# Optimization experiments

Hardware: AMD Instinct MI355X
Metric: run time of the kernel (lower is better)

Reference implementation:

```python
"""Bidirectional hybrid encoder trunk: DEPTH parallel-branch residual layers plus a final RMSNorm.

Each layer: h = RMSNorm(x); ONE combined input projection of h whose columns are split among
  branch A: HGRN2 gated linear recurrence with state expansion (8 heads, 128x128 state per head),
            one forward and one backward chunkwise scan with separate forget gates and lower bounds,
            summed, per-head RMSNorm, times a SiLU gate path;
  branch B: chunked spatial gating unit (gMLP), u * (W_s v + b) with a full (bidirectional) 128x128
            position-mixing matrix per channel group over chunks of 128 positions, times a SiLU gate path;
  two per-channel sigmoid merge gates computed from h.
Branches are projected to D_MODEL, merged as sigmoid(g_A)*P_A(y_A) + sigmoid(g_B)*P_B(y_B), passed
through ONE output projection and added to the residual stream.

Input  x: (BATCH, SEQ, D_MODEL) float32.  Output: (BATCH, SEQ, D_MODEL).
"""
import jax, jax.numpy as jnp
from jax import lax

D_MODEL = 1024
BATCH = 8
SEQ = 4096
DEPTH = 4

HGRN_KDIM = 128
HGRN_VDIM = 128
HGRN_HEADS = D_MODEL // HGRN_KDIM
HGRN_WIDTH = HGRN_HEADS * HGRN_KDIM
GLA_CHUNK = 64
SG_CHUNK = 128
SG_GROUP_CH = 128
SG_GROUPS = D_MODEL // SG_GROUP_CH
SG_WIDTH = SG_GROUPS * SG_GROUP_CH
IN_SPLITS = (HGRN_WIDTH, HGRN_WIDTH, HGRN_WIDTH, HGRN_WIDTH, HGRN_WIDTH,
             SG_WIDTH, SG_WIDTH, SG_WIDTH, D_MODEL, D_MODEL)
IN_WIDTH = 5 * HGRN_WIDTH + 3 * SG_WIDTH + 2 * D_MODEL
RMS_EPS = 1e-6
LN_EPS = 1e-5
LB_FLOOR = 1e-20


def _rmsnorm(x, w, eps=RMS_EPS):
    xf = x.astype(jnp.float32)
    y = xf * lax.rsqrt(jnp.mean(xf * xf, axis=-1, keepdims=True) + eps)
    return (y * w.astype(jnp.float32)).astype(x.dtype)


def _layernorm(x, w, b, eps=LN_EPS):
    xf = x.astype(jnp.float32)
    mu = jnp.mean(xf, axis=-1, keepdims=True)
    var = jnp.mean(jnp.square(xf - mu), axis=-1, keepdims=True)
    y = (xf - mu) * lax.rsqrt(var + eps)
    return (y * w.astype(jnp.float32) + b.astype(jnp.float32)).astype(x.dtype)


def _gla_chunked(q, k, v, log_f):
    """S_t = diag(f_t) S_{t-1} + k_t v_t^T ; o_t = S_t^T q_t, chunkwise.
    q, k, log_f: (B, H, S, dk); v: (B, H, S, dv); returns (B, H, S, dv)."""
    b, h, s, dk = q.shape
    dv = v.shape[-1]
    n = s // GLA_CHUNK

    def to_chunks(t):
        return jnp.moveaxis(t.reshape(b, h, n, GLA_CHUNK, t.shape[-1]), 2, 0)

    qc, kc, vc = to_chunks(q), to_chunks(k), to_chunks(v)
    gc = jnp.cumsum(to_chunks(log_f), axis=-2)
    mask = jnp.tril(jnp.ones((GLA_CHUNK, GLA_CHUNK), dtype=bool))[:, :, None]

    def step(state, xs):
        qb, kb, vb, gb = xs
        diff = gb[..., :, None, :] - gb[..., None, :, :]
        decay = jnp.where(mask, jnp.exp(jnp.where(mask, diff, 0.0)), 0.0)
        attn = jnp.einsum('bhtd,bhsd,bhtsd->bhts', qb, kb, decay)
        o = jnp.einsum('bhts,bhsv->bhtv', attn, vb)
        o = o + jnp.einsum('bhtd,bhdv->bhtv', qb * jnp.exp(gb), state)
        g_last = gb[..., -1:, :]
        k_dec = kb * jnp.exp(g_last - gb)
        state = state * jnp.exp(g_last[..., 0, :])[..., None] + jnp.einsum('bhsd,bhsv->bhdv', k_dec, vb)
        return state, o

    state0 = jnp.zeros((b, h, dk, dv), jnp.float32)
    _, outs = lax.scan(step, state0, (qc, kc, vc, gc))
    return jnp.moveaxis(outs, 0, 2).reshape(b, h, s, dv)


def _hgrn2_forget(f_raw, lb):
    """f = lb + (1 - lb) * sigmoid(z); returns (k = 1 - f, log f) in float32."""
    z = f_raw.astype(jnp.float32)
    k = (1.0 - lb) * jax.nn.sigmoid(-z)
    log_f = jnp.logaddexp(jnp.log(jnp.maximum(lb, LB_FLOOR)),
                          jnp.log1p(-lb) + jax.nn.log_sigmoid(z))
    return k, log_f


def _hgrn2_branch(q_raw, ffwd_raw, fbwd_raw, i_raw, g_raw, lb_fwd, lb_bwd, gnorm_w):
    """Bidirectional HGRN2 with output group norm and SiLU gate. Inputs (B,S,HGRN_WIDTH)."""
    b, s, _ = q_raw.shape

    def heads(t):
        return t.reshape(b, s, HGRN_HEADS, -1).transpose(0, 2, 1, 3).astype(jnp.float32)

    def flip(t):
        return jnp.flip(t, axis=2)

    q = heads(jax.nn.silu(q_raw)) * (HGRN_KDIM ** -0.5)
    v = heads(i_raw)
    k_f, g_f = _hgrn2_forget(ffwd_raw, lb_fwd)
    k_b, g_b = _hgrn2_forget(fbwd_raw, lb_bwd)
    o_fwd = _gla_chunked(q, heads(k_f), v, heads(g_f))
    o_bwd = flip(_gla_chunked(flip(q), flip(heads(k_b)), flip(v), flip(heads(g_b))))
    o = (o_fwd + o_bwd).transpose(0, 2, 1, 3)
    o = _rmsnorm(o, gnorm_w).reshape(b, s, HGRN_HEADS * HGRN_VDIM)
    return (o * jax.nn.silu(g_raw.astype(jnp.float32))).astype(q_raw.dtype)


def _spatial_gating_branch(u_raw, v_raw, g_raw, ln_w, ln_b, w_s, b_s):
    """gMLP spatial gating over chunks of SG_CHUNK positions, per channel group, with SiLU gate."""
    b, s, _ = u_raw.shape
    u = jax.nn.gelu(u_raw)
    v = _layernorm(jax.nn.gelu(v_raw), ln_w, ln_b)
    vc = v.reshape(b, s // SG_CHUNK, SG_CHUNK, SG_GROUPS, SG_GROUP_CH)
    mixed = jnp.einsum('gts,bnsgc->bntgc', w_s, vc) + b_s.T[None, None, :, :, None]
    return u * mixed.reshape(b, s, SG_WIDTH) * jax.nn.silu(g_raw)


def setup_inputs(seed: int = 0) -> dict:
    key = jax.random.key(seed)
    ks = jax.random.split(key, 16)
    f32 = jnp.float32
    x = jax.random.normal(ks[0], (BATCH, SEQ, D_MODEL), f32)
    norm_w = 1.0 + 0.05 * jax.random.normal(ks[1], (DEPTH, D_MODEL), f32)
    w_in = jax.random.normal(ks[2], (DEPTH, D_MODEL, IN_WIDTH), f32) * D_MODEL ** -0.5
    lower_bounds = 0.1 * jax.random.normal(ks[3], (DEPTH, 2, HGRN_WIDTH), f32)
    gnorm_w = 1.0 + 0.05 * jax.random.normal(ks[4], (DEPTH, HGRN_VDIM), f32)
    ln_w = 1.0 + 0.05 * jax.random.normal(ks[5], (DEPTH, SG_WIDTH), f32)
    ln_b = 0.02 * jax.random.normal(ks[6], (DEPTH, SG_WIDTH), f32)
    w_s = jax.random.normal(ks[7], (DEPTH, SG_GROUPS, SG_CHUNK, SG_CHUNK), f32) * SG_CHUNK ** -0.5
    b_s = 1.0 + 0.1 * jax.random.normal(ks[8], (DEPTH, SG_GROUPS, SG_CHUNK), f32)
    w_proj_a = jax.random.normal(ks[9], (DEPTH, HGRN_WIDTH, D_MODEL), f32) * HGRN_WIDTH ** -0.5
    w_proj_b = jax.random.normal(ks[10], (DEPTH, SG_WIDTH, D_MODEL), f32) * SG_WIDTH ** -0.5
    w_out = jax.random.normal(ks[11], (DEPTH, D_MODEL, D_MODEL), f32) * D_MODEL ** -0.5
    final_norm_w = 1.0 + 0.05 * jax.random.normal(ks[12], (D_MODEL,), f32)
    return {"x": x, "norm_w": norm_w, "w_in": w_in, "lower_bounds": lower_bounds,
            "gnorm_w": gnorm_w, "ln_w": ln_w, "ln_b": ln_b, "w_s": w_s, "b_s": b_s,
            "w_proj_a": w_proj_a, "w_proj_b": w_proj_b, "w_out": w_out,
            "final_norm_w": final_norm_w}


def reference(x, norm_w, w_in, lower_bounds, gnorm_w, ln_w, ln_b, w_s, b_s,
              w_proj_a, w_proj_b, w_out, final_norm_w):
    lb = jax.nn.softmax(lower_bounds.astype(jnp.float32), axis=0)
    lb = jnp.cumsum(lb, axis=0) - lb[0]
    split_points = []
    acc = 0
    for size in IN_SPLITS[:-1]:
        acc += size
        split_points.append(acc)
    for layer in range(DEPTH):
        h = _rmsnorm(x, norm_w[layer])
        proj = jnp.einsum('bsd,de->bse', h, w_in[layer])
        (q_raw, ffwd_raw, fbwd_raw, i_raw, ga_raw,
         u_raw, v_raw, gb_raw, ma_raw, mb_raw) = jnp.split(proj, split_points, axis=-1)
        y_a = _hgrn2_branch(q_raw, ffwd_raw, fbwd_raw, i_raw, ga_raw,
                            lb[layer, 0], lb[layer, 1], gnorm_w[layer])
        y_b = _spatial_gating_branch(u_raw, v_raw, gb_raw, ln_w[layer], ln_b[layer],
                                     w_s[layer], b_s[layer])
        merged = (jax.nn.sigmoid(ma_raw) * jnp.einsum('bsw,wd->bsd', y_a, w_proj_a[layer])
                  + jax.nn.sigmoid(mb_raw) * jnp.einsum('bsw,wd->bsd', y_b, w_proj_b[layer]))
        x = x + jnp.einsum('bsd,de->bse', merged, w_out[layer])
    return _rmsnorm(x, final_norm_w)
```

## Files before the change

### kernel.hip

```cpp
#include <hip/hip_runtime.h>
#include <hip/hip_cooperative_groups.h>
#include <cstdio>
namespace cg = cooperative_groups;

#define LAS __attribute__((address_space(3)))
#define DI __device__ __forceinline__
typedef unsigned short bf16_t;
typedef short bf16x8 __attribute__((ext_vector_type(8)));
typedef float f32x4 __attribute__((ext_vector_type(4)));
typedef float f32x2 __attribute__((ext_vector_type(2)));
typedef float f32x16 __attribute__((ext_vector_type(16)));
typedef unsigned u32x4 __attribute__((ext_vector_type(4)));
typedef unsigned u32x2 __attribute__((ext_vector_type(2)));
typedef __bf16 bf16v2 __attribute__((ext_vector_type(2)));

constexpr int D = 1024, SEQ = 4096, MH = 16384, M_ALL = 32768, DEPTH = 4, NIN = 10240;
constexpr int LDS_BYTES = 147456;
constexpr float LOG2E = 1.4426950408889634f;
constexpr size_t ARR = (size_t)MH * D;

constexpr size_t WS_WIN = 1ull << 20;
constexpr size_t WS_WA = WS_WIN + (size_t)DEPTH * NIN * D * 2;
constexpr size_t WS_WB = WS_WA + (size_t)DEPTH * D * D * 2;
constexpr size_t WS_WO = WS_WB + (size_t)DEPTH * D * D * 2;
constexpr size_t WS_H = WS_WO + (size_t)DEPTH * D * D * 2;
constexpr size_t WS_OUT9 = WS_H + (size_t)M_ALL * D * 2;
constexpr size_t WS_OF = WS_OUT9 + 9 * ARR * 2;
constexpr size_t WS_OB = WS_OF + ARR * 2;
constexpr size_t WS_END = WS_OB + ARR * 2;

DI unsigned pk2(float lo, float hi) { f32x2 v = {lo, hi}; bf16v2 r = __builtin_convertvector(v, bf16v2); return __builtin_bit_cast(unsigned, r); }
DI float bflo(unsigned w) { return __uint_as_float(w << 16); }
DI float bfhi(unsigned w) { return __uint_as_float(w & 0xffff0000u); }
DI float fexp2(float x) { return __builtin_amdgcn_exp2f(x); }
DI float frcp(float x) { return __builtin_amdgcn_rcpf(x); }
DI float sigmoidf_(float x) { return frcp(1.0f + fexp2(-x * LOG2E)); }
DI float siluf_(float x) { return x * sigmoidf_(x); }
DI float geluf_(float x) { const float t = x + 0.044715f * x * x * x; return x * frcp(1.0f + fexp2(-2.3022082f * t)); }
DI float wave_sum(float v) {
#pragma unroll
    for (int o = 1; o < 64; o <<= 1) v += __shfl_xor(v, o);
    return v;
}
#define LDS_WAIT() asm volatile("s_waitcnt lgkmcnt(0)" ::: "memory")
DI int opaque_tid() { int t = threadIdx.x; asm volatile("" : "+v"(t)); return t; }


#define XB_TMO      128
#define XB_XCNT(j)  (256  + 64 * (j))
#define XB_XSUB(j)  (1280 + 64 * (j))
#define XB_XGEN(j)  (2304 + 64 * (j))
#define XB_TOP      3328
#define XB_TOPGEN   3392
#define XCD_BAR_WORDS 3456
#define XB_SPIN_CAP (1u << 18)
DI unsigned xb_ld(unsigned* p)              { return __hip_atomic_load(p, __ATOMIC_RELAXED, __HIP_MEMORY_SCOPE_AGENT); }
DI unsigned xb_add(unsigned* p, unsigned v) { return __hip_atomic_fetch_add(p, v, __ATOMIC_RELAXED, __HIP_MEMORY_SCOPE_AGENT); }
DI unsigned xb_xcc_id() { return (unsigned)__builtin_amdgcn_s_getreg((3 << 11) | 20) & 0xFu; }
#define XB_SPIN(cond, bar) do { unsigned _sp = 0; while (cond) { __builtin_amdgcn_s_sleep(1); \
    if ((++_sp & 255u) == 0u) { if (xb_ld(&(bar)[XB_TMO])) break; if (_sp > XB_SPIN_CAP) { atomicAdd(&(bar)[XB_TMO], 1u); break; } } } } while (0)
struct XcdBarrier { unsigned* bar; unsigned x; volatile LAS unsigned* st; };
DI XcdBarrier xcd_barrier_post(unsigned* bar, volatile LAS unsigned* st) {
    XcdBarrier b; b.bar = bar; b.x = xb_xcc_id(); b.st = st;
    if (threadIdx.x == 0) (void)xb_add(&bar[XB_XCNT(b.x)], 1u);
    return b;
}
DI void xcd_barrier_complete(unsigned* bar, unsigned x, unsigned& nloc, unsigned& nx) {
    const unsigned G = gridDim.x * gridDim.y * gridDim.z;
    unsigned sum, cnt, mine, sp = 0u;
    for (;;) {
        sum = 0u; cnt = 0u; mine = 0u;
#pragma unroll
        for (unsigned j = 0; j < 16; ++j) { const unsigned c = xb_ld(&bar[XB_XCNT(j)]); sum += c; cnt += (c > 0u) ? 1u : 0u; mine = (j == x) ? c : mine; }
        if (sum == G) break;
        __builtin_amdgcn_s_sleep(1);
        if ((++sp & 255u) == 0u) { if (xb_ld(&bar[XB_TMO])) break; if (sp > XB_SPIN_CAP) { atomicAdd(&bar[XB_TMO], 1u); break; } }
    }
    nloc = mine > 0u ? mine : 1u; nx = cnt > 0u ? cnt : 1u;
}
DI void xcd_barrier(const XcdBarrier& b) {
    asm volatile("s_waitcnt vmcnt(0)" ::: "memory");
    __syncthreads();
    if (threadIdx.x == 0) {
        unsigned* bar = b.bar;
        __builtin_amdgcn_s_waitcnt(0);
        unsigned nloc = b.st[0], nx = b.st[1];
        if (nloc == 0u) { xcd_barrier_complete(bar, b.x, nloc, nx); b.st[0] = nloc; b.st[1] = nx; }
        const unsigned old = xb_add(&bar[XB_XSUB(b.x)], 1u);
        const unsigned gen = old / nloc;
        if (old + 1u == (gen + 1u) * nloc) {
            __builtin_amdgcn_fence(__ATOMIC_RELEASE, "agent");
            asm volatile("s_waitcnt vmcnt(0)" ::: "memory");
            const unsigned og = xb_add(&bar[XB_TOP], 1u);
            const unsigned tg = og / nx;
            if (og + 1u == (tg + 1u) * nx) xb_add(&bar[XB_TOPGEN], 1u);
            else XB_SPIN(xb_ld(&bar[XB_TOPGEN]) == tg, bar);
            __builtin_amdgcn_fence(__ATOMIC_ACQUIRE, "agent");
            xb_add(&bar[XB_XGEN(b.x)], 1u);
            asm volatile("s_waitcnt vmcnt(0)" ::: "memory");
        } else {
            XB_SPIN(xb_ld(&bar[XB_XGEN(b.x)]) == gen, bar);
            __builtin_amdgcn_fence(__ATOMIC_ACQUIRE, "agent");
            asm volatile("s_waitcnt vmcnt(0)" ::: "memory");
        }
    }
    __syncthreads();
}

namespace pg8 {
constexpr int BM = 256, BK = 64, HALF = 128, HTB = HALF * BK * 2, STAGE_BYTES = 8 * HTB, NXCD = 8, WGM = 8;
DI int lds_byte(int r, int c) { const int st = (r >> 4) * 2 + (c >> 5), rr = r & 15, cc = c & 31, ob = rr * 64 + cc * 2; return st * 1024 + (ob ^ (((ob >> 9) & 1) << 5)); }
DI void stage_rc(int b, int& R, int& C) { const int st = b / 1024, sb = b % 1024, swz = sb ^ (((sb >> 9) & 1) << 5); R = (st >> 1) * 16 + swz / 64; C = (st & 1) * 32 + (swz % 64) / 2; }
DI int perm32(int rho) { const int n = rho >> 4, i = rho & 15; return 8 * (i >> 2) + 4 * n + (i & 3); }

struct Unit { int pm, pn, sel; };
struct Gemm { const bf16_t* A0; const bf16_t* A1; const bf16_t* B0; const bf16_t* B1; int K; };
struct Order {
    int nM, nN, nwg, G, c, dual;
    DI void init(int M, int N, int G_, int c_, int dual_) { nM = M / BM; nN = N / BM; nwg = nM * nN; G = G_; c = c_; dual = dual_; }
    DI bool next(int i, Unit& u) const {
        const int ti = dual ? (i >> 1) : i; u.sel = dual ? (i & 1) : 0;
        const long L = (long)ti * G + c; if (L >= nwg) return false;
        int wgid = (int)L; { const int q = nwg / NXCD, r = nwg % NXCD, xcd = wgid % NXCD, off = wgid / NXCD; wgid = (xcd < r ? xcd * (q + 1) : r * (q + 1) + (xcd - r) * q) + off; }
        const int nig = WGM * nN, gid = wgid / nig, fm = gid * WGM, gsz = (nM - fm) < WGM ? (nM - fm) : WGM;
        u.pm = fm + ((wgid % nig) % gsz); u.pn = (wgid % nig) / gsz; return true;
    }
};

template <class Epi>
DI void gemm_phase(LAS unsigned char* lds, const Gemm g, const Order& S, const Epi& E) {
    const int tid = opaque_tid(), wid = __builtin_amdgcn_readfirstlane(tid >> 6), lane = tid & 63, wr = wid >> 2, wc = wid & 3, fr = lane & 15, fq = lane >> 4;
    const int K = g.K, nt = K / BK;
    unsigned voffA[2], voffB[2];
#pragma unroll
    for (int i = 0; i < 2; ++i) { int R, C; stage_rc(tid * 16 + i * 8192, R, C); const int Rb = Epi::PERM ? ((R & ~31) + perm32(R & 31)) : R;
        voffA[i] = (unsigned)(R * K + C) * 2u; voffB[i] = (unsigned)(Rb * K + C) * 2u; }
    const size_t kstep = (size_t)(BK * 2);
    const size_t hstep = (size_t)HALF * K * 2;
    const size_t tstep = 2 * hstep;
    const unsigned ldsw = (unsigned)wid * 1024u;
    const int aoff = lds_byte(wr * 64 + fr, fq * 8), boff = lds_byte(wc * 32 + fr, fq * 8);
#define PG8_SA(b, h) (((b) * 2 + (h)) * HTB)
#define PG8_SB(b, h) ((4 + (b) * 2 + (h)) * HTB)
#define PG8_STAGE(bufoff, gbase, voff) do { _Pragma("unroll") for (int _i = 0; _i < 2; ++_i) \
        __builtin_amdgcn_global_load_lds((const unsigned*)((const char*)(gbase) + (voff)[_i]), (LAS unsigned*)(lds + (bufoff) + ldsw + _i * 8192), 16, 0, 0); } while (0)
#define PG8_LDA(dst, b, h) do { _Pragma("unroll") for (int m = 0; m < 4; ++m) _Pragma("unroll") for (int k = 0; k < 2; ++k) dst[m][k] = *(const LAS bf16x8*)(lds + PG8_SA(b, h) + aoff + m * 2048 + k * 1024); } while (0)
#define PG8_LDB(dst, b, h) do { _Pragma("unroll") for (int n = 0; n < 2; ++n) _Pragma("unroll") for (int k = 0; k < 2; ++k) dst[n][k] = *(const LAS bf16x8*)(lds + PG8_SB(b, h) + boff + n * 2048 + k * 1024); } while (0)
#define PG8_MMA(ai, bj, At, Bt) do { __builtin_amdgcn_s_setprio(1); _Pragma("unroll") for (int m = 0; m < 4; ++m) _Pragma("unroll") for (int n = 0; n < 2; ++n) _Pragma("unroll") for (int k = 0; k < 2; ++k) \
        acc[ai][bj][m][n] = __builtin_amdgcn_mfma_f32_16x16x32_bf16(Bt[n][k], At[m][k], acc[ai][bj][m][n], 0, 0, 0); __builtin_amdgcn_s_setprio(0); } while (0)
#define PG8_WAIT_V(n) asm volatile("s_waitcnt vmcnt(" #n ")" ::: "memory")
#define PG8_WAIT_L(n) asm volatile("s_waitcnt lgkmcnt(" #n ")" ::: "memory")
#define PG8_BAR __builtin_amdgcn_s_barrier()
#define PG8_SCHED __builtin_amdgcn_sched_barrier(0)
    Unit cur, nxt; int ui = 0;
    if (!S.next(0, cur)) return;
    f32x4 acc[2][2][4][2];
#pragma unroll
    for (int a = 0; a < 2; ++a)
#pragma unroll
        for (int b = 0; b < 2; ++b)
#pragma unroll
            for (int m = 0; m < 4; ++m)
#pragma unroll
                for (int n = 0; n < 2; ++n) acc[a][b][m][n] = (f32x4){0.f, 0.f, 0.f, 0.f};
    bf16x8 At[4][2], B0[2][2], B1[2][2];
    const char* cA = (const char*)(cur.sel ? g.A1 : g.A0) + (size_t)cur.pm * tstep; const char* cB = (const char*)(cur.sel ? g.B1 : g.B0) + (size_t)cur.pn * tstep;
    PG8_STAGE(PG8_SB(0, 0), cB, voffB); PG8_STAGE(PG8_SB(0, 1), cB + hstep, voffB); PG8_STAGE(PG8_SA(0, 0), cA, voffA); PG8_STAGE(PG8_SA(0, 1), cA + hstep, voffA);
    if (wr == 1) PG8_BAR;
    PG8_WAIT_V(2); PG8_BAR;
    PG8_STAGE(PG8_SB(1, 0), cB + kstep, voffB); PG8_STAGE(PG8_SA(1, 0), cA + kstep, voffA); PG8_STAGE(PG8_SB(1, 1), cB + hstep + kstep, voffB);
    PG8_WAIT_V(6); PG8_BAR;
    for (;;) {
        const bool has_next = S.next(ui + 1, nxt);
        const char* nA = has_next ? (const char*)(nxt.sel ? g.A1 : g.A0) + (size_t)nxt.pm * tstep : cA; const char* nB = has_next ? (const char*)(nxt.sel ? g.B1 : g.B0) + (size_t)nxt.pn * tstep : cB;
        for (int t = 0; t < nt; t += 2) {
            const bool last = (t == nt - 2);
            const char* a1 = cA + (size_t)(t + 1) * kstep;
            const char* a2 = last ? nA : cA + (size_t)(t + 2) * kstep; const char* b2 = last ? nB : cB + (size_t)(t + 2) * kstep;
            const char* a3 = a2 + kstep; const char* b3 = b2 + kstep;
            PG8_LDB(B0, 0, 0); PG8_LDB(B1, 0, 1); PG8_SCHED; PG8_LDA(At, 0, 0); PG8_STAGE(PG8_SA(1, 1), a1 + hstep, voffA);
            PG8_WAIT_V(8); PG8_WAIT_L(0); PG8_BAR; PG8_MMA(0, 0, At, B0); PG8_MMA(0, 1, At, B1); PG8_BAR; PG8_SCHED;
            PG8_LDA(At, 0, 1); PG8_STAGE(PG8_SB(0, 0), b2, voffB); PG8_STAGE(PG8_SB(0, 1), b2 + hstep, voffB); PG8_STAGE(PG8_SA(0, 0), a2, voffA);
            PG8_WAIT_V(8); PG8_WAIT_L(0); PG8_BAR; PG8_MMA(1, 0, At, B0); PG8_MMA(1, 1, At, B1); PG8_BAR; PG8_SCHED;
            PG8_LDB(B0, 1, 0); PG8_LDB(B1, 1, 1); PG8_SCHED; PG8_LDA(At, 1, 0); PG8_STAGE(PG8_SA(0, 1), a2 + hstep, voffA);
            PG8_WAIT_V(8); PG8_WAIT_L(0); PG8_BAR; PG8_MMA(0, 0, At, B0); PG8_MMA(0, 1, At, B1); PG8_BAR; PG8_SCHED;
            PG8_LDA(At, 1, 1); PG8_STAGE(PG8_SB(1, 0), b3, voffB); PG8_STAGE(PG8_SB(1, 1), b3 + hstep, voffB); PG8_STAGE(PG8_SA(1, 0), a3, voffA);
            PG8_WAIT_V(8); PG8_WAIT_L(0); PG8_BAR; PG8_MMA(1, 0, At, B0); PG8_MMA(1, 1, At, B1); PG8_BAR; PG8_SCHED;
        }
        if (wr == 0) PG8_BAR;
        E(acc, cur, wr, wc, fr, fq);
        if (!has_next) break;
#pragma unroll
        for (int a = 0; a < 2; ++a)
#pragma unroll
            for (int b = 0; b < 2; ++b)
#pragma unroll
                for (int m = 0; m < 4; ++m)
#pragma unroll
                    for (int n = 0; n < 2; ++n) acc[a][b][m][n] = (f32x4){0.f, 0.f, 0.f, 0.f};
        cur = nxt; cA = nA; cB = nB; ++ui;
        if (wr == 1) PG8_BAR;
    }
    PG8_WAIT_V(0);
    PG8_BAR;
#undef PG8_SA
#undef PG8_SB
#undef PG8_STAGE
#undef PG8_LDA
#undef PG8_LDB
#undef PG8_MMA
#undef PG8_WAIT_V
#undef PG8_WAIT_L
#undef PG8_BAR
#undef PG8_SCHED
}
}

template <int ACT> DI float act_fn(float x) {
    if (ACT == 0) return x;
    if (ACT == 1) return siluf_(x) * 0.08838834764831845f;
    if (ACT == 2) return siluf_(x);
    if (ACT == 3) return geluf_(x);
    return sigmoidf_(x);
}
template <int ACT> DI void store_act(const f32x4 (&acc)[2][2][4][2], bf16_t* base, int row0, int col0) {
#pragma unroll
    for (int ai = 0; ai < 2; ++ai)
#pragma unroll
        for (int m = 0; m < 4; ++m) { bf16_t* rowp = base + (size_t)(row0 + ai * 128 + m * 16) * D + col0;
#pragma unroll
            for (int bj = 0; bj < 2; ++bj) { const f32x4 v0 = acc[ai][bj][m][0], v1 = acc[ai][bj][m][1];
                u32x4 w; w.x = pk2(act_fn<ACT>(v0[0]), act_fn<ACT>(v0[1])); w.y = pk2(act_fn<ACT>(v0[2]), act_fn<ACT>(v0[3]));
                w.z = pk2(act_fn<ACT>(v1[0]), act_fn<ACT>(v1[1])); w.w = pk2(act_fn<ACT>(v1[2]), act_fn<ACT>(v1[3]));
                *(u32x4*)(rowp + bj * 128) = w; } }
}
struct EpiInProj {
    static constexpr bool PERM = true;
    bf16_t* out9;
    DI void operator()(const f32x4 (&acc)[2][2][4][2], const pg8::Unit& u, int wr, int wc, int fr, int fq) const {
        const int pn = u.pn, row0 = u.pm * 256 + wr * 64 + fr, cl = wc * 32 + 8 * fq;
        if (pn >= 20 && pn < 28) {
            bf16_t* base = out9 + 5 * ARR; const int col0 = 128 * (pn - 20) + cl;
#pragma unroll
            for (int ai = 0; ai < 2; ++ai)
#pragma unroll
                for (int m = 0; m < 4; ++m) { bf16_t* rowp = base + (size_t)(row0 + ai * 128 + m * 16) * D + col0;
                    const f32x4 u0 = acc[ai][0][m][0], u1 = acc[ai][0][m][1], g0 = acc[ai][1][m][0], g1 = acc[ai][1][m][1];
                    u32x4 w; w.x = pk2(geluf_(u0[0]) * siluf_(g0[0]), geluf_(u0[1]) * siluf_(g0[1])); w.y = pk2(geluf_(u0[2]) * siluf_(g0[2]), geluf_(u0[3]) * siluf_(g0[3]));
                    w.z = pk2(geluf_(u1[0]) * siluf_(g1[0]), geluf_(u1[1]) * siluf_(g1[1])); w.w = pk2(geluf_(u1[2]) * siluf_(g1[2]), geluf_(u1[3]) * siluf_(g1[3]));
                    *(u32x4*)rowp = w; }
            return;
        }
        int idx, ct;
        if (pn < 20) { idx = pn >> 2; ct = pn & 3; } else if (pn < 32) { idx = 6; ct = pn - 28; } else { idx = 7 + ((pn - 32) >> 2); ct = (pn - 32) & 3; }
        bf16_t* base = out9 + (size_t)idx * ARR; const int col0 = 256 * ct + cl;
        if (idx == 0) store_act<1>(acc, base, row0, col0);
        else if (idx <= 3) store_act<0>(acc, base, row0, col0);
        else if (idx == 4) store_act<2>(acc, base, row0, col0);
        else if (idx == 6) store_act<3>(acc, base, row0, col0);
        else store_act<4>(acc, base, row0, col0);
    }
};
struct EpiProjAB {
    static constexpr bool PERM = true;
    const bf16_t* SMA; const bf16_t* SMB; bf16_t* MG;
    DI void operator()(const f32x4 (&acc)[2][2][4][2], const pg8::Unit& u, int wr, int wc, int fr, int fq) const {
        const int row0 = u.pm * 256 + wr * 64 + fr, col0 = u.pn * 256 + wc * 32 + 8 * fq;
        const bf16_t* gate = u.sel ? SMB : SMA;
#pragma unroll
        for (int ai = 0; ai < 2; ++ai)
#pragma unroll
            for (int m = 0; m < 4; ++m) { const size_t off = (size_t)(row0 + ai * 128 + m * 16) * D + col0;
#pragma unroll
                for (int bj = 0; bj < 2; ++bj) { const f32x4 v0 = acc[ai][bj][m][0], v1 = acc[ai][bj][m][1];
                    const u32x4 gw = *(const u32x4*)(gate + off + bj * 128);
                    float o[8] = {v0[0] * bflo(gw.x), v0[1] * bfhi(gw.x), v0[2] * bflo(gw.y), v0[3] * bfhi(gw.y), v1[0] * bflo(gw.z), v1[1] * bfhi(gw.z), v1[2] * bflo(gw.w), v1[3] * bfhi(gw.w)};
                    if (u.sel) { const u32x4 tw = *(const u32x4*)(MG + off + bj * 128);
                        o[0] += bflo(tw.x); o[1] += bfhi(tw.x); o[2] += bflo(tw.y); o[3] += bfhi(tw.y); o[4] += bflo(tw.z); o[5] += bfhi(tw.z); o[6] += bflo(tw.w); o[7] += bfhi(tw.w); }
                    u32x4 w; w.x = pk2(o[0], o[1]); w.y = pk2(o[2], o[3]); w.z = pk2(o[4], o[5]); w.w = pk2(o[6], o[7]);
                    *(u32x4*)(MG + off + bj * 128) = w; }
                asm volatile("" ::: "memory"); }
    }
};
struct EpiResid {
    static constexpr bool PERM = false;
    const float* xin; float* out;
    DI void operator()(const f32x4 (&acc)[2][2][4][2], const pg8::Unit& u, int wr, int wc, int fr, int fq) const {
        const int row0 = u.pm * 256 + wr * 64 + fr, col0 = u.pn * 256 + wc * 32 + 4 * fq;
#pragma unroll
        for (int ai = 0; ai < 2; ++ai)
#pragma unroll
            for (int m = 0; m < 4; ++m) { const size_t off = (size_t)(row0 + ai * 128 + m * 16) * D + col0;
#pragma unroll
                for (int bj = 0; bj < 2; ++bj)
#pragma unroll
                    for (int n = 0; n < 2; ++n) { const f32x4 xv = *(const f32x4*)(xin + off + bj * 128 + n * 16); *(f32x4*)(out + off + bj * 128 + n * 16) = xv + acc[ai][bj][m][n]; }
                asm volatile("" ::: "memory"); }
    }
};

DI int src_col(int nv) {
    if (nv < 5120) return nv;
    if (nv < 7168) { const int t = (nv - 5120) >> 8, w = (nv - 5120) & 255; return w < 128 ? 5120 + 128 * t + w : 7168 + 128 * t + (w - 128); }
    if (nv < 8192) return 6144 + (nv - 7168);
    return nv;
}
DI void transpose_item(const float* W, int N, bf16_t* WT, int k0, int nsrc0, int nvirt0, LAS float* scr, int lane) {
#pragma unroll 8
    for (int i = 0; i < 32; ++i) { const int kk = 2 * i + (lane >> 5); scr[kk * 33 + (lane & 31)] = W[(size_t)(k0 + kk) * N + nsrc0 + (lane & 31)]; }
    LDS_WAIT();
    const int c = lane & 7;
#pragma unroll
    for (int j = 0; j < 4; ++j) { const int n = (lane >> 3) + 8 * j; const LAS float* s = scr + (8 * c) * 33 + n;
        u32x4 o; o.x = pk2(s[0 * 33], s[1 * 33]); o.y = pk2(s[2 * 33], s[3 * 33]); o.z = pk2(s[4 * 33], s[5 * 33]); o.w = pk2(s[6 * 33], s[7 * 33]);
        *(u32x4*)(WT + (size_t)(nvirt0 + n) * D + k0 + 8 * c) = o; }
    LDS_WAIT();
}
DI void phase_prep(LAS unsigned char* lds, const float* w_in, const float* wa, const float* wb, const float* wo, unsigned char* ws, int G) {
    const int tid_ = opaque_tid(); const int lane = tid_ & 63, wave = __builtin_amdgcn_readfirstlane(tid_ >> 6);
    LAS float* scr = (LAS float*)(lds + wave * 16384);
    const int gw = blockIdx.x * 8 + wave, NGW = G * 8;
    constexpr int I_IN = 16 * 320, I_P = 16 * 32, PER_L = I_IN + 3 * I_P;
    for (int it = gw; it < DEPTH * PER_L; it += NGW) {
        const int l = it / PER_L; int r = it % PER_L;
        if (r < I_IN) { const int kb = r / 320, nb = r % 320; transpose_item(w_in + (size_t)l * D * NIN, NIN, (bf16_t*)(ws + WS_WIN) + (size_t)l * NIN * D, 64 * kb, src_col(32 * nb), 32 * nb, scr, lane); continue; }
        r -= I_IN; const int which = r / I_P; r %= I_P; const int kb = r / 32, nb = r % 32;
        const float* W = (which == 0 ? wa : which == 1 ? wb : wo) + (size_t)l * D * D;
        bf16_t* WT = (bf16_t*)(ws + (which == 0 ? WS_WA : which == 1 ? WS_WB : WS_WO)) + (size_t)l * D * D;
        transpose_item(W, D, WT, 64 * kb, 32 * nb, 32 * nb, scr, lane);
    }
}
DI void phase_rms_bf16(const float* x, const float* w, bf16_t* h, int nrows, int G) {
    const int tid_ = opaque_tid(); const int lane = tid_ & 63, wave = __builtin_amdgcn_readfirstlane(tid_ >> 6);
    const int gw = blockIdx.x * 8 + wave, NGW = G * 8;
    f32x4 wv[4];
#pragma unroll
    for (int j = 0; j < 4; ++j) wv[j] = ((const f32x4*)w)[lane + 64 * j];
    for (int m = gw; m < nrows; m += NGW) {
        const f32x4* xr = (const f32x4*)(x + (size_t)m * D) + lane; f32x4 v[4]; float s = 0.f;
#pragma unroll
        for (int j = 0; j < 4; ++j) { v[j] = xr[64 * j]; s += (v[j].x * v[j].x + v[j].y * v[j].y) + (v[j].z * v[j].z + v[j].w * v[j].w); }
        const float rstd = rsqrtf(wave_sum(s) * (1.0f / D) + 1e-6f);
        u32x2* o8 = (u32x2*)(h + (size_t)m * D) + lane;
#pragma unroll
        for (int j = 0; j < 4; ++j) { u32x2 o; o.x = pk2(v[j].x * rstd * wv[j].x, v[j].y * rstd * wv[j].y); o.y = pk2(v[j].z * rstd * wv[j].z, v[j].w * rstd * wv[j].w); o8[64 * j] = o; }
    }
}
DI void phase_final(float* x, const float* w, int nrows, int G) {
    const int tid_ = opaque_tid(); const int lane = tid_ & 63, wave = __builtin_amdgcn_readfirstlane(tid_ >> 6);
    const int gw = blockIdx.x * 8 + wave, NGW = G * 8;
    f32x4 wv[4];
#pragma unroll
    for (int j = 0; j < 4; ++j) wv[j] = ((const f32x4*)w)[lane + 64 * j];
    for (int m = gw; m < nrows; m += NGW) {
        f32x4* xr = (f32x4*)(x + (size_t)m * D) + lane; f32x4 v[4]; float s = 0.f;
#pragma unroll
        for (int j = 0; j < 4; ++j) { v[j] = xr[64 * j]; s += (v[j].x * v[j].x + v[j].y * v[j].y) + (v[j].z * v[j].z + v[j].w * v[j].w); }
        const float rstd = rsqrtf(wave_sum(s) * (1.0f / D) + 1e-6f);
#pragma unroll
        for (int j = 0; j < 4; ++j) xr[64 * j] = v[j] * rstd * wv[j];
    }
}
DI void phase_ya(const bf16_t* OF, const bf16_t* OB, const bf16_t* SGA, const float* gw_, bf16_t* YA, int G) {
    const int tid_ = opaque_tid(); const int lane = tid_ & 63, wave = __builtin_amdgcn_readfirstlane(tid_ >> 6);
    const int gw = blockIdx.x * 8 + wave, NGW = G * 8;
    f32x4 gv[4];
#pragma unroll
    for (int j = 0; j < 4; ++j) gv[j] = *(const f32x4*)(gw_ + ((16 * lane) & 127) + 4 * j);
    for (int m = gw; m < MH; m += NGW) {
        const size_t off = (size_t)m * D + 16 * lane;
        const u32x4 a0 = *(const u32x4*)(OF + off), a1 = *(const u32x4*)(OF + off + 8), b0 = *(const u32x4*)(OB + off), b1 = *(const u32x4*)(OB + off + 8);
        const u32x4 s0 = *(const u32x4*)(SGA + off), s1 = *(const u32x4*)(SGA + off + 8);
        const unsigned aw[8] = {a0.x, a0.y, a0.z, a0.w, a1.x, a1.y, a1.z, a1.w}, bw[8] = {b0.x, b0.y, b0.z, b0.w, b1.x, b1.y, b1.z, b1.w}, sw[8] = {s0.x, s0.y, s0.z, s0.w, s1.x, s1.y, s1.z, s1.w};
        float o[16]; float ss = 0.f;
#pragma unroll
        for (int w = 0; w < 8; ++w) { o[2 * w] = bflo(aw[w]) + bflo(bw[w]); o[2 * w + 1] = bfhi(aw[w]) + bfhi(bw[w]); ss += o[2 * w] * o[2 * w] + o[2 * w + 1] * o[2 * w + 1]; }
        ss += __shfl_xor(ss, 1); ss += __shfl_xor(ss, 2); ss += __shfl_xor(ss, 4);
        const float rstd = rsqrtf(ss * (1.0f / 128.0f) + 1e-6f);
        unsigned ow[8];
#pragma unroll
        for (int w = 0; w < 8; ++w) { const float g0 = gv[w >> 1][(2 * w) & 3], g1 = gv[w >> 1][(2 * w + 1) & 3];
            ow[w] = pk2(o[2 * w] * rstd * g0 * bflo(sw[w]), o[2 * w + 1] * rstd * g1 * bfhi(sw[w])); }
        *(u32x4*)(YA + off) = (u32x4){ow[0], ow[1], ow[2], ow[3]}; *(u32x4*)(YA + off + 8) = (u32x4){ow[4], ow[5], ow[6], ow[7]};
    }
}

#define MFMA32(a, b, c) __builtin_amdgcn_mfma_f32_32x32x16_bf16((a), (b), (c), 0, 0, 0)
DI void scan_item(LAS unsigned char* lds, const bf16_t* Q, const bf16_t* Z, const bf16_t* Iv, bf16_t* O, const float* lbraw, int layer, int b, int h, int dir, int dvq) {
    const int tid = opaque_tid(), lane = tid & 63, wave = __builtin_amdgcn_readfirstlane(tid >> 6);
    const int r = lane & 31, hh = lane >> 5, j = tid >> 3, cgp = tid & 7;
    LAS float* LF = (LAS float*)(lds); LAS float* GG = (LAS float*)(lds + 32768);
    LAS bf16_t* QS = (LAS bf16_t*)(lds + 65536);
    LAS bf16_t* KS = (LAS bf16_t*)(lds + 82944);
    LAS bf16_t* KT = (LAS bf16_t*)(lds + 100352);
    LAS bf16_t* VT = (LAS bf16_t*)(lds + 118784);
    LAS bf16_t* PS = (LAS bf16_t*)(lds + 123392);
    LAS bf16_t* ST = (LAS bf16_t*)(lds + 132608);
    LAS float* LBF = (LAS float*)(lds + 141312); LAS float* OML = LBF + 128;
    __syncthreads();
    if (tid < 128) {
        float v[4], mx = -1e30f;
#pragma unroll
        for (int l = 0; l < 4; ++l) { v[l] = lbraw[l * 2048 + tid]; mx = fmaxf(mx, v[l]); }
        float den = 0.f;
#pragma unroll
        for (int l = 0; l < 4; ++l) { v[l] = __expf(v[l] - mx); den += v[l]; }
        float lb = 0.f;
#pragma unroll
        for (int l = 1; l < 4; ++l) if (l <= layer) lb += v[l];
        lb = lb / den;
        LBF[tid] = fmaxf(lb, 1e-20f); OML[tid] = 1.0f - lb;
    }
    const size_t rowbase = (size_t)b * SEQ;
    const int coloff = h * 128 + 16 * cgp, vcol = h * 128 + dvq * 32 + 4 * cgp;
    u32x4 qv0, qv1, zv0, zv1; u32x2 vv;
    {
        const int c0 = dir ? 63 : 0; const size_t row = rowbase + c0 * 64 + (dir ? 63 - j : j);
        qv0 = *(const u32x4*)(Q + row * D + coloff); qv1 = *(const u32x4*)(Q + row * D + coloff + 8);
        zv0 = *(const u32x4*)(Z + row * D + coloff); zv1 = *(const u32x4*)(Z + row * D + coloff + 8);
        vv = *(const u32x2*)(Iv + row * D + vcol);
    }
    __syncthreads();
    f32x16 S;
#pragma unroll
    for (int i = 0; i < 16; ++i) S[i] = 0.f;
    for (int st = 0; st < 64; ++st) {
        const int c = dir ? 63 - st : st;
        float kk[16];
        {
            f32x4 lf4[4];
            const unsigned zw[8] = {zv0.x, zv0.y, zv0.z, zv0.w, zv1.x, zv1.y, zv1.z, zv1.w};
#pragma unroll
            for (int q4 = 0; q4 < 4; ++q4) {
                const f32x4 lb4 = *(const LAS f32x4*)(LBF + 16 * cgp + 4 * q4), om4 = *(const LAS f32x4*)(OML + 16 * cgp + 4 * q4);
#pragma unroll
                for (int e4 = 0; e4 < 4; ++e4) { const int idx = 4 * q4 + e4; const unsigned w = zw[idx >> 1];
                    float z = (idx & 1) ? bfhi(w) : bflo(w); z = fminf(fmaxf(z, -30.f), 30.f);
                    const float e = fexp2(-z * LOG2E), sg = frcp(1.0f + e);
                    const float f = lb4[e4] + om4[e4] * sg; kk[idx] = om4[e4] * e * sg; lf4[q4][e4] = __builtin_amdgcn_logf(f); }
                *(LAS f32x4*)(LF + j * 128 + 16 * cgp + 4 * q4) = lf4[q4];
            }
        }
        __syncthreads();
        {
            const int ch = tid & 127, qt = wave >> 1; float s = 0.f;
            for (int blk = 0; blk <= qt; ++blk) {
                float v[16];
#pragma unroll
                for (int i = 0; i < 16; ++i) v[i] = LF[(16 * blk + i) * 128 + ch];
#pragma unroll
                for (int i = 0; i < 16; ++i) { s += v[i]; v[i] = s; }
                if (blk == qt) {
#pragma unroll
                    for (int i = 0; i < 16; ++i) GG[(16 * blk + i) * 128 + ch] = v[i];
                }
            }
        }
        __syncthreads();
        {
            const unsigned qw[8] = {qv0.x, qv0.y, qv0.z, qv0.w, qv1.x, qv1.y, qv1.z, qv1.w};
            unsigned qo[8], ko[8];
#pragma unroll
            for (int q4 = 0; q4 < 4; ++q4) {
                const f32x4 g4 = *(const LAS f32x4*)(GG + j * 128 + 16 * cgp + 4 * q4), r4 = *(const LAS f32x4*)(GG + 31 * 128 + 16 * cgp + 4 * q4);
                float qt_[4], kt_[4];
#pragma unroll
                for (int e4 = 0; e4 < 4; ++e4) { const int idx = 4 * q4 + e4; const unsigned w = qw[idx >> 1]; const float qf = (idx & 1) ? bfhi(w) : bflo(w);
                    const float dq = g4[e4] - r4[e4];
                    qt_[e4] = qf * fexp2(fminf(dq, 100.f)); kt_[e4] = kk[idx] * fexp2(fminf(-dq, 100.f)); }
                qo[2 * q4] = pk2(qt_[0], qt_[1]); qo[2 * q4 + 1] = pk2(qt_[2], qt_[3]); ko[2 * q4] = pk2(kt_[0], kt_[1]); ko[2 * q4 + 1] = pk2(kt_[2], kt_[3]);
            }
            *(LAS u32x4*)(QS + j * 136 + 16 * cgp) = (u32x4){qo[0], qo[1], qo[2], qo[3]}; *(LAS u32x4*)(QS + j * 136 + 16 * cgp + 8) = (u32x4){qo[4], qo[5], qo[6], qo[7]};
            *(LAS u32x4*)(KS + j * 136 + 16 * cgp) = (u32x4){ko[0], ko[1], ko[2], ko[3]}; *(LAS u32x4*)(KS + j * 136 + 16 * cgp + 8) = (u32x4){ko[4], ko[5], ko[6], ko[7]};
#pragma unroll
            for (int w = 0; w < 8; ++w) { KT[(16 * cgp + 2 * w) * 72 + j] = (bf16_t)(ko[w] & 0xffffu); KT[(16 * cgp + 2 * w + 1) * 72 + j] = (bf16_t)(ko[w] >> 16); }
            VT[(4 * cgp + 0) * 72 + j] = (bf16_t)(vv.x & 0xffffu); VT[(4 * cgp + 1) * 72 + j] = (bf16_t)(vv.x >> 16);
            VT[(4 * cgp + 2) * 72 + j] = (bf16_t)(vv.y & 0xffffu); VT[(4 * cgp + 3) * 72 + j] = (bf16_t)(vv.y >> 16);
            if (st < 63) {
                const int cn = dir ? c - 1 : c + 1; const size_t row = rowbase + cn * 64 + (dir ? 63 - j : j);
                qv0 = *(const u32x4*)(Q + row * D + coloff); qv1 = *(const u32x4*)(Q + row * D + coloff + 8);
                zv0 = *(const u32x4*)(Z + row * D + coloff); zv1 = *(const u32x4*)(Z + row * D + coloff + 8);
                vv = *(const u32x2*)(Iv + row * D + vcol);
            }
        }
        __syncthreads();
        if (wave < 4) {
            const int d = 32 * wave + r;
            const float g31 = GG[31 * 128 + d], g63 = GG[63 * 128 + d];
            const float e1 = fexp2(g31), e2 = fexp2(g63 - g31);
#pragma unroll
            for (int i = 0; i < 16; ++i) { S[i] *= e1; }
#pragma unroll
            for (int i = 0; i < 16; i += 2) { const unsigned p = pk2(S[i], S[i + 1]); const int v0 = (i & 3) + 8 * (i >> 2) + 4 * hh;
                ST[v0 * 136 + d] = (bf16_t)(p & 0xffffu); ST[(v0 + 1) * 136 + d] = (bf16_t)(p >> 16); }
#pragma unroll
            for (int ks = 0; ks < 4; ++ks) { const bf16x8 a = *(const LAS bf16x8*)(VT + r * 72 + 16 * ks + 8 * hh), bb = *(const LAS bf16x8*)(KT + d * 72 + 16 * ks + 8 * hh); S = MFMA32(a, bb, S); }
#pragma unroll
            for (int i = 0; i < 16; ++i) S[i] *= e2;
        } else if (wave < 7) {
            const int tm = (wave == 6) ? 1 : 0, tn = (wave == 4) ? 0 : 1;
            f32x16 acc;
#pragma unroll
            for (int i = 0; i < 16; ++i) acc[i] = 0.f;
#pragma unroll
            for (int ks = 0; ks < 8; ++ks) { const bf16x8 a = *(const LAS bf16x8*)(KS + (32 * tm + r) * 136 + 16 * ks + 8 * hh), bb = *(const LAS bf16x8*)(QS + (32 * tn + r) * 136 + 16 * ks + 8 * hh); acc = MFMA32(a, bb, acc); }
            const int t = 32 * tn + r;
#pragma unroll
            for (int g = 0; g < 4; ++g) { const int s0 = 32 * tm + 8 * g + 4 * hh;
                const float p0 = (s0 + 0 <= t) ? acc[4 * g + 0] : 0.f, p1 = (s0 + 1 <= t) ? acc[4 * g + 1] : 0.f, p2 = (s0 + 2 <= t) ? acc[4 * g + 2] : 0.f, p3 = (s0 + 3 <= t) ? acc[4 * g + 3] : 0.f;
                *(LAS u32x2*)(PS + t * 72 + s0) = (u32x2){pk2(p0, p1), pk2(p2, p3)}; }
        }
        __syncthreads();
        if (wave == 4 || wave == 5) {
            const int tn = wave - 4;
            f32x16 acc;
#pragma unroll
            for (int i = 0; i < 16; ++i) acc[i] = 0.f;
#pragma unroll
            for (int ks = 0; ks < 4; ++ks) { if (ks < 2 * (tn + 1)) { const bf16x8 a = *(const LAS bf16x8*)(VT + r * 72 + 16 * ks + 8 * hh), bb = *(const LAS bf16x8*)(PS + (32 * tn + r) * 72 + 16 * ks + 8 * hh); acc = MFMA32(a, bb, acc); } }
#pragma unroll
            for (int ks = 0; ks < 8; ++ks) { const bf16x8 a = *(const LAS bf16x8*)(ST + r * 136 + 16 * ks + 8 * hh), bb = *(const LAS bf16x8*)(QS + (32 * tn + r) * 136 + 16 * ks + 8 * hh); acc = MFMA32(a, bb, acc); }
            const int jj = 32 * tn + r; const size_t row = rowbase + c * 64 + (dir ? 63 - jj : jj);
            bf16_t* op = O + row * D + h * 128 + dvq * 32 + 4 * hh;
#pragma unroll
            for (int g = 0; g < 4; ++g) *(u32x2*)(op + 8 * g) = (u32x2){pk2(acc[4 * g], acc[4 * g + 1]), pk2(acc[4 * g + 2], acc[4 * g + 3])};
        }
    }
}

DI void spatial_item(LAS unsigned char* lds, const bf16_t* GV, bf16_t* UG, const float* ln_w, const float* ln_b, const float* w_s, const float* b_s, int b, int n) {
    const int tid = opaque_tid(), lane = tid & 63, wave = __builtin_amdgcn_readfirstlane(tid >> 6);
    const int r = lane & 31, hh = lane >> 5;
    LAS f32x2* STAT = (LAS f32x2*)(lds);
    LAS bf16_t* VL = (LAS bf16_t*)(lds + 1024);
    LAS bf16_t* WS = (LAS bf16_t*)(lds + 1024 + 34816);
    const size_t rowbase = (size_t)b * SEQ + (size_t)n * 128;
    __syncthreads();
    for (int i = 0; i < 16; ++i) {
        const int s = wave * 16 + i; const bf16_t* p = GV + (rowbase + s) * D + 16 * lane;
        const u32x4 a0 = *(const u32x4*)p, a1 = *(const u32x4*)(p + 8);
        const unsigned aw[8] = {a0.x, a0.y, a0.z, a0.w, a1.x, a1.y, a1.z, a1.w};
        float s1 = 0.f, s2 = 0.f;
#pragma unroll
        for (int w = 0; w < 8; ++w) { const float x0 = bflo(aw[w]), x1 = bfhi(aw[w]); s1 += x0 + x1; s2 += x0 * x0 + x1 * x1; }
        s1 = wave_sum(s1); s2 = wave_sum(s2);
        const float mean = s1 * (1.0f / D), var = fmaxf(s2 * (1.0f / D) - mean * mean, 0.f);
        if (lane == 0) STAT[s] = (f32x2){mean, rsqrtf(var + 1e-5f)};
    }
    __syncthreads();
    for (int g = 0; g < 8; ++g) {
        {
            const int s = tid >> 2, cq = tid & 3; const f32x2 st = STAT[s];
            const bf16_t* p = GV + (rowbase + s) * D + 128 * g + 32 * cq;
#pragma unroll
            for (int q = 0; q < 4; ++q) { const u32x4 a = *(const u32x4*)(p + 8 * q); const unsigned aw[4] = {a.x, a.y, a.z, a.w};
                const f32x4 w0 = *(const f32x4*)(ln_w + 128 * g + 32 * cq + 8 * q), w1 = *(const f32x4*)(ln_w + 128 * g + 32 * cq + 8 * q + 4);
                const f32x4 c0 = *(const f32x4*)(ln_b + 128 * g + 32 * cq + 8 * q), c1 = *(const f32x4*)(ln_b + 128 * g + 32 * cq + 8 * q + 4);
                const float wv[8] = {w0.x, w0.y, w0.z, w0.w, w1.x, w1.y, w1.z, w1.w}, bv[8] = {c0.x, c0.y, c0.z, c0.w, c1.x, c1.y, c1.z, c1.w};
#pragma unroll
                for (int w = 0; w < 4; ++w) { const float y0 = (bflo(aw[w]) - st.x) * st.y * wv[2 * w] + bv[2 * w], y1 = (bfhi(aw[w]) - st.x) * st.y * wv[2 * w + 1] + bv[2 * w + 1];
                    const unsigned pk = pk2(y0, y1); const int c = 32 * cq + 8 * q + 2 * w;
                    VL[c * 136 + s] = (bf16_t)(pk & 0xffffu); VL[(c + 1) * 136 + s] = (bf16_t)(pk >> 16); } }
            const int t = tid >> 2, sq = tid & 3; const float* wp = w_s + ((size_t)g * 128 + t) * 128 + 32 * sq;
#pragma unroll
            for (int q = 0; q < 4; ++q) { const f32x4 x0 = *(const f32x4*)(wp + 8 * q), x1 = *(const f32x4*)(wp + 8 * q + 4);
                *(LAS u32x4*)(WS + t * 136 + 32 * sq + 8 * q) = (u32x4){pk2(x0.x, x0.y), pk2(x0.z, x0.w), pk2(x1.x, x1.y), pk2(x1.z, x1.w)}; }
        }
        __syncthreads();
        {
            const int cm = wave & 3;
#pragma unroll
            for (int tt = 0; tt < 2; ++tt) {
                const int tn = 2 * (wave >> 2) + tt;
                f32x16 acc;
#pragma unroll
                for (int i = 0; i < 16; ++i) acc[i] = 0.f;
#pragma unroll
                for (int ks = 0; ks < 8; ++ks) { const bf16x8 a = *(const LAS bf16x8*)(VL + (32 * cm + r) * 136 + 16 * ks + 8 * hh), bb = *(const LAS bf16x8*)(WS + (32 * tn + r) * 136 + 16 * ks + 8 * hh); acc = MFMA32(a, bb, acc); }
                const int t = 32 * tn + r; const float bias = b_s[g * 128 + t];
                bf16_t* up = UG + (rowbase + t) * D + 128 * g + 32 * cm + 4 * hh;
#pragma unroll
                for (int q = 0; q < 4; ++q) { const u32x2 uw = *(const u32x2*)(up + 8 * q);
                    *(u32x2*)(up + 8 * q) = (u32x2){pk2(bflo(uw.x) * (acc[4 * q] + bias), bfhi(uw.x) * (acc[4 * q + 1] + bias)), pk2(bflo(uw.y) * (acc[4 * q + 2] + bias), bfhi(uw.y) * (acc[4 * q + 3] + bias))}; }
            }
        }
        __syncthreads();
    }
}

struct Args { const float* in[13]; float* out; unsigned char* ws; int ph_lo, ph_hi; };
constexpr int NPH = 46;

__global__ void __launch_bounds__(512, 2) mega(Args a) {
    extern __shared__ __attribute__((aligned(16))) unsigned char shm[];
    LAS unsigned char* lds = (LAS unsigned char*)shm;
    cg::grid_group grid = cg::this_grid();
    const int G = gridDim.x, blk = blockIdx.x;
    unsigned char* ws = a.ws;
    const float* x0 = a.in[0];
    bf16_t* Hb = (bf16_t*)(ws + WS_H); bf16_t* out9 = (bf16_t*)(ws + WS_OUT9);
    bf16_t* Qb = out9, *ZFb = out9 + ARR, *ZBb = out9 + 2 * ARR, *Ib = out9 + 3 * ARR, *SGAb = out9 + 4 * ARR, *UGb = out9 + 5 * ARR, *GVb = out9 + 6 * ARR, *SMAb = out9 + 7 * ARR, *SMBb = out9 + 8 * ARR;
    bf16_t* OFb = (bf16_t*)(ws + WS_OF); bf16_t* OBb = (bf16_t*)(ws + WS_OB);
    bf16_t* MGb = Qb;
    volatile LAS unsigned* bst = (volatile LAS unsigned*)(lds + LDS_BYTES - 16);
    if (threadIdx.x < 4) bst[threadIdx.x] = 0u;
    if (blk == 0) for (int i = threadIdx.x; i < XCD_BAR_WORDS; i += 512) ((unsigned*)ws)[i] = 0u;
    __syncthreads();
    XcdBarrier xb; xb.bar = (unsigned*)ws; xb.x = 0; xb.st = bst;
    for (int ph = a.ph_lo; ph < a.ph_hi; ++ph) {
        if (ph == a.ph_lo + 1) { grid.sync(); xb = xcd_barrier_post((unsigned*)ws, bst); }
        else if (ph > a.ph_lo + 1) xcd_barrier(xb);
        if (ph == 0) { phase_prep(lds, a.in[2], a.in[9], a.in[10], a.in[11], ws, G); continue; }
        if (ph == NPH - 1) { phase_final(a.out, a.in[12], M_ALL, G); continue; }
        const int q = ph - 1, l = q / 11, rr = q % 11;
        const float* xin = (l == 0) ? x0 : a.out;
        if (rr == 0) { phase_rms_bf16(xin, a.in[1] + l * D, Hb, M_ALL, G); continue; }
        const int hf = (rr - 1) / 5, k = (rr - 1) % 5;
        bf16_t* Hh = Hb + (size_t)hf * ARR;
        if (k == 0) {
            pg8::Gemm g{Hh, Hh, (const bf16_t*)(ws + WS_WIN) + (size_t)l * NIN * D, (const bf16_t*)(ws + WS_WIN) + (size_t)l * NIN * D, D};
            pg8::Order S; S.init(MH, NIN, G, blk, 0);
            EpiInProj E{out9};
            pg8::gemm_phase<EpiInProj>(lds, g, S, E);
        } else if (k == 1) {
            for (int it = blk; it < 256; it += G) {
                const int xcd = it & 7, idx = it >> 3, grp = xcd * 8 + (idx >> 2), dvq = idx & 3;
                const int b = grp >> 4, h = (grp >> 1) & 7, dir = grp & 1;
                scan_item(lds, Qb, dir ? ZBb : ZFb, Ib, dir ? OBb : OFb, a.in[3] + dir * 1024 + h * 128, l, b, h, dir, dvq);
            }
            for (int it = blk; it < 128; it += G)
                spatial_item(lds, GVb, UGb, a.in[5] + l * D, a.in[6] + l * D, a.in[7] + (size_t)l * 8 * 128 * 128, a.in[8] + l * 8 * 128, it >> 5, it & 31);
        } else if (k == 2) {
            phase_ya(OFb, OBb, SGAb, a.in[4] + l * 128, Hh, G);
        } else if (k == 3) {
            pg8::Gemm g{Hh, UGb, (const bf16_t*)(ws + WS_WA) + (size_t)l * D * D, (const bf16_t*)(ws + WS_WB) + (size_t)l * D * D, D};
            pg8::Order S; S.init(MH, D, G, blk, 1);
            EpiProjAB E{SMAb, SMBb, MGb};
            pg8::gemm_phase<EpiProjAB>(lds, g, S, E);
        } else {
            pg8::Gemm g{MGb, MGb, (const bf16_t*)(ws + WS_WO) + (size_t)l * D * D, (const bf16_t*)(ws + WS_WO) + (size_t)l * D * D, D};
            pg8::Order S; S.init(MH, D, G, blk, 0);
            EpiResid E{xin + (size_t)hf * ARR, a.out + (size_t)hf * ARR};
            pg8::gemm_phase<EpiResid>(lds, g, S, E);
        }
    }
}

extern "C" void kernel_launch(void* const* d_in, const int* in_sizes, int n_in, void* d_out, int out_size, void* d_ws, size_t ws_size, hipStream_t stream) {
    static int grid = 0;
    if (grid == 0) {
        if (n_in != 13 || ws_size < WS_END) { fprintf(stderr, "kernel_launch: unexpected inputs (n_in %d, ws %zu, need %zu)\n", n_in, ws_size, (size_t)WS_END); grid = -1; return; }
        int dev = 0, cus = 0, per_cu = 0;
        hipGetDevice(&dev); hipDeviceGetAttribute(&cus, hipDeviceAttributeMultiprocessorCount, dev);
        if (hipFuncSetAttribute((const void*)mega, hipFuncAttributeMaxDynamicSharedMemorySize, LDS_BYTES) != hipSuccess) { fprintf(stderr, "kernel_launch: hipFuncSetAttribute failed\n"); grid = -1; return; }
        if (hipOccupancyMaxActiveBlocksPerMultiprocessor(&per_cu, (const void*)mega, 512, LDS_BYTES) != hipSuccess || per_cu < 1) { fprintf(stderr, "kernel_launch: occupancy query gave %d\n", per_cu); per_cu = 1; }
        (void)hipGetLastError();
        grid = cus * 1;
        fprintf(stderr, "kernel_launch: cus %d per_cu %d grid %d\n", cus, per_cu, grid);
    }
    if (grid < 0) return;
    Args a{};
    for (int i = 0; i < 13; ++i) a.in[i] = (const float*)d_in[i];
    a.out = (float*)d_out; a.ws = (unsigned char*)d_ws; a.ph_lo = 0; a.ph_hi = NPH;
    void* args[] = {&a};
    hipError_t e = hipLaunchCooperativeKernel((const void*)mega, dim3(grid), dim3(512), args, LDS_BYTES, stream);
    if (e != hipSuccess) fprintf(stderr, "kernel_launch: cooperative launch failed: %s (grid %d)\n", hipGetErrorString(e), grid);
}
```

Measured before the change: 7.380 ms.

## Split GLA scan into parallel intra-chunk, chunk-state scan, and output phases

The old design ran one sequential 64-step chunk scan per (batch, head, direction, dv-quarter) work item. That left only 256 items to spread over the CUs, and each one walked its chunks serially. The new code turns the scan into three phases: a parallel per-chunk phase that computes intra-chunk outputs and per-chunk state contributions into a workspace, a cross-chunk state recurrence phase, and a combine phase that also fuses the per-head RMSNorm and gate. LayerNorm statistics for the spatial branch get their own phase, and weight transposition is now done per layer into a single buffer instead of for all layers up front. The cost is extra workspace traffic for the per-chunk states and more grid barriers per layer.

```diff
diff --git a/kernel.hip b/kernel.hip
--- a/kernel.hip
+++ b/kernel.hip
@@ -20,14 +20,17 @@
 constexpr size_t ARR = (size_t)MH * D;
 
 constexpr size_t WS_WIN = 1ull << 20;
-constexpr size_t WS_WA = WS_WIN + (size_t)DEPTH * NIN * D * 2;
-constexpr size_t WS_WB = WS_WA + (size_t)DEPTH * D * D * 2;
-constexpr size_t WS_WO = WS_WB + (size_t)DEPTH * D * D * 2;
-constexpr size_t WS_H = WS_WO + (size_t)DEPTH * D * D * 2;
+constexpr size_t WS_WA = WS_WIN + (size_t)NIN * D * 2;
+constexpr size_t WS_WB = WS_WA + (size_t)D * D * 2;
+constexpr size_t WS_WO = WS_WB + (size_t)D * D * 2;
+constexpr size_t WS_H = WS_WO + (size_t)D * D * 2;
 constexpr size_t WS_OUT9 = WS_H + (size_t)M_ALL * D * 2;
 constexpr size_t WS_OF = WS_OUT9 + 9 * ARR * 2;
-constexpr size_t WS_OB = WS_OF + ARR * 2;
-constexpr size_t WS_END = WS_OB + ARR * 2;
+constexpr size_t WS_X = WS_OF + 2 * ARR * 2;
+constexpr size_t WS_AC = WS_X + (size_t)64 * 64 * 16384 * 2;
+constexpr size_t WS_ST = WS_AC + (size_t)64 * 64 * 128 * 4;
+constexpr size_t WS_LBT = WS_ST + (size_t)MH * 8;
+constexpr size_t WS_END = WS_LBT + 4096 * 4;
 
 DI unsigned pk2(float lo, float hi) { f32x2 v = {lo, hi}; bf16v2 r = __builtin_convertvector(v, bf16v2); return __builtin_bit_cast(unsigned, r); }
 DI float bflo(unsigned w) { return __uint_as_float(w << 16); }
@@ -321,12 +324,12 @@
     LAS float* scr = (LAS float*)(lds + wave * 16384);
     const int gw = blockIdx.x * 8 + wave, NGW = G * 8;
     constexpr int I_IN = 16 * 320, I_P = 16 * 32, PER_L = I_IN + 3 * I_P;
-    for (int it = gw; it < DEPTH * PER_L; it += NGW) {
-        const int l = it / PER_L; int r = it % PER_L;
-        if (r < I_IN) { const int kb = r / 320, nb = r % 320; transpose_item(w_in + (size_t)l * D * NIN, NIN, (bf16_t*)(ws + WS_WIN) + (size_t)l * NIN * D, 64 * kb, src_col(32 * nb), 32 * nb, scr, lane); continue; }
+    for (int it = gw; it < PER_L; it += NGW) {
+        int r = it;
+        if (r < I_IN) { const int kb = r / 320, nb = r % 320; transpose_item(w_in, NIN, (bf16_t*)(ws + WS_WIN), 64 * kb, src_col(32 * nb), 32 * nb, scr, lane); continue; }
         r -= I_IN; const int which = r / I_P; r %= I_P; const int kb = r / 32, nb = r % 32;
-        const float* W = (which == 0 ? wa : which == 1 ? wb : wo) + (size_t)l * D * D;
-        bf16_t* WT = (bf16_t*)(ws + (which == 0 ? WS_WA : which == 1 ? WS_WB : WS_WO)) + (size_t)l * D * D;
+        const float* W = (which == 0 ? wa : which == 1 ? wb : wo);
+        bf16_t* WT = (bf16_t*)(ws + (which == 0 ? WS_WA : which == 1 ? WS_WB : WS_WO));
         transpose_item(W, D, WT, 64 * kb, 32 * nb, 32 * nb, scr, lane);
     }
 }
@@ -361,183 +364,143 @@
         for (int j = 0; j < 4; ++j) xr[64 * j] = v[j] * rstd * wv[j];
     }
 }
-DI void phase_ya(const bf16_t* OF, const bf16_t* OB, const bf16_t* SGA, const float* gw_, bf16_t* YA, int G) {
+#define MFMA32(a, b, c) __builtin_amdgcn_mfma_f32_32x32x16_bf16((a), (b), (c), 0, 0, 0)
+struct S1Regs { u32x4 q0, q1, z0, z1, v0, v1; };
+DI void s1_load(S1Regs& R, const bf16_t* Q, const bf16_t* Z, const bf16_t* Iv, int it, int tid) {
+    const int c = it & 63, dir = (it >> 6) & 1, h = (it >> 7) & 7, b = it >> 10, j = tid >> 3, cg = tid & 7;
+    const size_t off = ((size_t)b * SEQ + c * 64 + (dir ? 63 - j : j)) * D + h * 128 + 16 * cg;
+    const bf16_t* zp = Z + (size_t)dir * ARR;
+    R.q0 = *(const u32x4*)(Q + off); R.q1 = *(const u32x4*)(Q + off + 8);
+    R.z0 = *(const u32x4*)(zp + off); R.z1 = *(const u32x4*)(zp + off + 8);
+    R.v0 = *(const u32x4*)(Iv + off); R.v1 = *(const u32x4*)(Iv + off + 8);
+}
+DI void phase_s1(LAS unsigned char* lds, const bf16_t* Q, bf16_t* Z, const bf16_t* Iv, bf16_t* O, bf16_t* X, float* AC, const float* LBT, int G) {
+    const int tid = opaque_tid(), lane = tid & 63, wave = __builtin_amdgcn_readfirstlane(tid >> 6);
+    const int r = lane & 31, hh = lane >> 5, j8 = tid >> 3, cg8 = tid & 7;
+    LAS bf16_t* TQ = (LAS bf16_t*)(lds);
+    LAS bf16_t* TV = (LAS bf16_t*)(lds + 17408);
+    LAS bf16_t* TZ = (LAS bf16_t*)(lds + 34816);
+    LAS bf16_t* QS = (LAS bf16_t*)(lds + 52224);
+    LAS bf16_t* KS = (LAS bf16_t*)(lds + 69632);
+    LAS bf16_t* KHT = (LAS bf16_t*)(lds + 87040);
+    LAS bf16_t* VT = (LAS bf16_t*)(lds + 105472);
+    LAS bf16_t* PS = (LAS bf16_t*)(lds + 123904);
+    LAS bf16_t* DS = TQ;
+    S1Regs R;
+    int it = blockIdx.x;
+    if (it < 4096) s1_load(R, Q, Z, Iv, it, tid);
+    __syncthreads();
+    for (; it < 4096; it += G) {
+        const int c = it & 63, dir = (it >> 6) & 1, h = (it >> 7) & 7, b = it >> 10, seq = (b * 8 + h) * 2 + dir;
+        const size_t rowbase = (size_t)b * SEQ + c * 64;
+        *(LAS u32x4*)(TQ + j8 * 136 + 16 * cg8) = R.q0; *(LAS u32x4*)(TQ + j8 * 136 + 16 * cg8 + 8) = R.q1;
+        *(LAS u32x4*)(TZ + j8 * 136 + 16 * cg8) = R.z0; *(LAS u32x4*)(TZ + j8 * 136 + 16 * cg8 + 8) = R.z1;
+        *(LAS u32x4*)(TV + j8 * 136 + 16 * cg8) = R.v0; *(LAS u32x4*)(TV + j8 * 136 + 16 * cg8 + 8) = R.v1;
+        if (it + G < 4096) s1_load(R, Q, Z, Iv, it + G, tid);
+        __syncthreads();
+        {
+            const float* lp = LBT + dir * 2048 + h * 128 + 16 * wave;
+            const u32x4 z0 = *(const LAS u32x4*)(TZ + lane * 136 + 16 * wave), z1 = *(const LAS u32x4*)(TZ + lane * 136 + 16 * wave + 8);
+            const u32x4 q0 = *(const LAS u32x4*)(TQ + lane * 136 + 16 * wave), q1 = *(const LAS u32x4*)(TQ + lane * 136 + 16 * wave + 8);
+            const u32x4 v0 = *(const LAS u32x4*)(TV + lane * 136 + 16 * wave), v1 = *(const LAS u32x4*)(TV + lane * 136 + 16 * wave + 8);
+            const unsigned zw[8] = {z0.x, z0.y, z0.z, z0.w, z1.x, z1.y, z1.z, z1.w};
+            const unsigned qw[8] = {q0.x, q0.y, q0.z, q0.w, q1.x, q1.y, q1.z, q1.w};
+            const unsigned vw[8] = {v0.x, v0.y, v0.z, v0.w, v1.x, v1.y, v1.z, v1.w};
+            float kk[16], gg[16];
+#pragma unroll
+            for (int i = 0; i < 16; ++i) { const unsigned w = zw[i >> 1]; float z = (i & 1) ? bfhi(w) : bflo(w); z = fminf(fmaxf(z, -30.f), 30.f);
+                const float e = fexp2(-z * LOG2E), sg = frcp(1.0f + e); const float om = lp[1024 + i];
+                kk[i] = om * e * sg; gg[i] = __builtin_amdgcn_logf(lp[i] + om * sg); }
+#pragma unroll
+            for (int off = 1; off < 64; off <<= 1) {
+#pragma unroll
+                for (int i = 0; i < 16; ++i) { const float t = __shfl_up(gg[i], off); gg[i] += (lane >= off) ? t : 0.f; }
+            }
+            unsigned qo[8], ko[8], kh[8], qh[8];
+            float a16[16];
+#pragma unroll
+            for (int w = 0; w < 8; ++w) {
+                float qt_[2], kt_[2], kh_[2], qh_[2];
+#pragma unroll
+                for (int e2 = 0; e2 < 2; ++e2) { const int i = 2 * w + e2; const float qf = e2 ? bfhi(qw[w]) : bflo(qw[w]);
+                    const float Rr = __int_as_float(__builtin_amdgcn_readlane(__float_as_int(gg[i]), 31)), G63 = __int_as_float(__builtin_amdgcn_readlane(__float_as_int(gg[i]), 63));
+                    const float dq = gg[i] - Rr;
+                    qt_[e2] = qf * fexp2(fminf(dq, 100.f)); kt_[e2] = kk[i] * fexp2(fminf(-dq, 100.f));
+                    a16[i] = fexp2(gg[i]); kh_[e2] = kk[i] * fexp2(G63 - gg[i]); qh_[e2] = qf * a16[i]; }
+                qo[w] = pk2(qt_[0], qt_[1]); ko[w] = pk2(kt_[0], kt_[1]); kh[w] = pk2(kh_[0], kh_[1]); qh[w] = pk2(qh_[0], qh_[1]);
+            }
+            *(LAS u32x4*)(QS + lane * 136 + 16 * wave) = (u32x4){qo[0], qo[1], qo[2], qo[3]}; *(LAS u32x4*)(QS + lane * 136 + 16 * wave + 8) = (u32x4){qo[4], qo[5], qo[6], qo[7]};
+            *(LAS u32x4*)(KS + lane * 136 + 16 * wave) = (u32x4){ko[0], ko[1], ko[2], ko[3]}; *(LAS u32x4*)(KS + lane * 136 + 16 * wave + 8) = (u32x4){ko[4], ko[5], ko[6], ko[7]};
+            *(LAS u32x4*)(TZ + lane * 136 + 16 * wave) = (u32x4){qh[0], qh[1], qh[2], qh[3]}; *(LAS u32x4*)(TZ + lane * 136 + 16 * wave + 8) = (u32x4){qh[4], qh[5], qh[6], qh[7]};
+#pragma unroll
+            for (int w = 0; w < 8; ++w) {
+                KHT[(16 * wave + 2 * w) * 72 + lane] = (bf16_t)(kh[w] & 0xffffu); KHT[(16 * wave + 2 * w + 1) * 72 + lane] = (bf16_t)(kh[w] >> 16);
+                VT[(16 * wave + 2 * w) * 72 + lane] = (bf16_t)(vw[w] & 0xffffu); VT[(16 * wave + 2 * w + 1) * 72 + lane] = (bf16_t)(vw[w] >> 16);
+            }
+            if (lane == 63) { float* ap = AC + ((size_t)seq * 64 + c) * 128 + 16 * wave;
+#pragma unroll
+                for (int q4 = 0; q4 < 4; ++q4) *(f32x4*)(ap + 4 * q4) = (f32x4){a16[4 * q4], a16[4 * q4 + 1], a16[4 * q4 + 2], a16[4 * q4 + 3]}; }
+        }
+        __syncthreads();
+        {
+            if (wave < 3) {
+                const int tm = (wave == 2) ? 1 : 0, tn = (wave == 0) ? 0 : 1;
+                f32x16 acc;
+#pragma unroll
+                for (int i = 0; i < 16; ++i) acc[i] = 0.f;
+#pragma unroll
+                for (int ks = 0; ks < 8; ++ks) { const bf16x8 a = *(const LAS bf16x8*)(KS + (32 * tm + r) * 136 + 16 * ks + 8 * hh), bb = *(const LAS bf16x8*)(QS + (32 * tn + r) * 136 + 16 * ks + 8 * hh); acc = MFMA32(a, bb, acc); }
+                const int t = 32 * tn + r;
+#pragma unroll
+                for (int g = 0; g < 4; ++g) { const int s0 = 32 * tm + 8 * g + 4 * hh;
+                    const float p0 = (s0 + 0 <= t) ? acc[4 * g + 0] : 0.f, p1 = (s0 + 1 <= t) ? acc[4 * g + 1] : 0.f, p2 = (s0 + 2 <= t) ? acc[4 * g + 2] : 0.f, p3 = (s0 + 3 <= t) ? acc[4 * g + 3] : 0.f;
+                    *(LAS u32x2*)(PS + t * 72 + s0) = (u32x2){pk2(p0, p1), pk2(p2, p3)}; }
+            }
+            const int nd = (wave < 3) ? 1 : ((wave < 6) ? 3 : 2);
+            for (int k = 0; k < nd; ++k) {
+                const int tile = (wave < 3) ? 13 + wave : (wave - 3) + 5 * k;
+                const int dt = tile >> 2, vt = tile & 3;
+                f32x16 acc;
+#pragma unroll
+                for (int i = 0; i < 16; ++i) acc[i] = 0.f;
+#pragma unroll
+                for (int ks = 0; ks < 4; ++ks) { const bf16x8 a = *(const LAS bf16x8*)(KHT + (32 * dt + r) * 72 + 16 * ks + 8 * hh), bb = *(const LAS bf16x8*)(VT + (32 * vt + r) * 72 + 16 * ks + 8 * hh); acc = MFMA32(a, bb, acc); }
+                LAS bf16_t* xp = DS + (32 * vt + r) * 136 + 32 * dt + 4 * hh;
+#pragma unroll
+                for (int g = 0; g < 4; ++g) *(LAS u32x2*)(xp + 8 * g) = (u32x2){pk2(acc[4 * g], acc[4 * g + 1]), pk2(acc[4 * g + 2], acc[4 * g + 3])};
+            }
+            {
+                bf16_t* zp = Z + (size_t)dir * ARR + (rowbase + (dir ? 63 - j8 : j8)) * D + h * 128 + 16 * cg8;
+                *(u32x4*)zp = *(const LAS u32x4*)(TZ + j8 * 136 + 16 * cg8); *(u32x4*)(zp + 8) = *(const LAS u32x4*)(TZ + j8 * 136 + 16 * cg8 + 8);
+            }
+        }
+        __syncthreads();
+        {
+            const int vt = wave & 3, tn = wave >> 2;
+            f32x16 acc;
+#pragma unroll
+            for (int i = 0; i < 16; ++i) acc[i] = 0.f;
+#pragma unroll
+            for (int ks = 0; ks < 4; ++ks) { if (ks < 2 * (tn + 1)) { const bf16x8 a = *(const LAS bf16x8*)(VT + (32 * vt + r) * 72 + 16 * ks + 8 * hh), bb = *(const LAS bf16x8*)(PS + (32 * tn + r) * 72 + 16 * ks + 8 * hh); acc = MFMA32(a, bb, acc); } }
+            LAS bf16_t* op = QS + (32 * tn + r) * 136 + 32 * vt + 4 * hh;
+#pragma unroll
+            for (int g = 0; g < 4; ++g) *(LAS u32x2*)(op + 8 * g) = (u32x2){pk2(acc[4 * g], acc[4 * g + 1]), pk2(acc[4 * g + 2], acc[4 * g + 3])};
+            bf16_t* xb = X + ((size_t)seq * 64 + c) * 16384;
+#pragma unroll
+            for (int k = 0; k < 4; ++k) { const int id = tid + 512 * k, v = id >> 4, sg = id & 15; *(u32x4*)(xb + v * 128 + 8 * sg) = *(const LAS u32x4*)(DS + v * 136 + 8 * sg); }
+        }
+        __syncthreads();
+        {
+            bf16_t* op = O + (size_t)dir * ARR + (rowbase + (dir ? 63 - j8 : j8)) * D + h * 128 + 16 * cg8;
+            *(u32x4*)op = *(const LAS u32x4*)(QS + j8 * 136 + 16 * cg8); *(u32x4*)(op + 8) = *(const LAS u32x4*)(QS + j8 * 136 + 16 * cg8 + 8);
+        }
+    }
+}
+DI void phase_lnstats(const bf16_t* GV, f32x2* STATS, int G) {
     const int tid_ = opaque_tid(); const int lane = tid_ & 63, wave = __builtin_amdgcn_readfirstlane(tid_ >> 6);
     const int gw = blockIdx.x * 8 + wave, NGW = G * 8;
-    f32x4 gv[4];
-#pragma unroll
-    for (int j = 0; j < 4; ++j) gv[j] = *(const f32x4*)(gw_ + ((16 * lane) & 127) + 4 * j);
     for (int m = gw; m < MH; m += NGW) {
-        const size_t off = (size_t)m * D + 16 * lane;
-        const u32x4 a0 = *(const u32x4*)(OF + off), a1 = *(const u32x4*)(OF + off + 8), b0 = *(const u32x4*)(OB + off), b1 = *(const u32x4*)(OB + off + 8);
-        const u32x4 s0 = *(const u32x4*)(SGA + off), s1 = *(const u32x4*)(SGA + off + 8);
-        const unsigned aw[8] = {a0.x, a0.y, a0.z, a0.w, a1.x, a1.y, a1.z, a1.w}, bw[8] = {b0.x, b0.y, b0.z, b0.w, b1.x, b1.y, b1.z, b1.w}, sw[8] = {s0.x, s0.y, s0.z, s0.w, s1.x, s1.y, s1.z, s1.w};
-        float o[16]; float ss = 0.f;
-#pragma unroll
-        for (int w = 0; w < 8; ++w) { o[2 * w] = bflo(aw[w]) + bflo(bw[w]); o[2 * w + 1] = bfhi(aw[w]) + bfhi(bw[w]); ss += o[2 * w] * o[2 * w] + o[2 * w + 1] * o[2 * w + 1]; }
-        ss += __shfl_xor(ss, 1); ss += __shfl_xor(ss, 2); ss += __shfl_xor(ss, 4);
-        const float rstd = rsqrtf(ss * (1.0f / 128.0f) + 1e-6f);
-        unsigned ow[8];
-#pragma unroll
-        for (int w = 0; w < 8; ++w) { const float g0 = gv[w >> 1][(2 * w) & 3], g1 = gv[w >> 1][(2 * w + 1) & 3];
-            ow[w] = pk2(o[2 * w] * rstd * g0 * bflo(sw[w]), o[2 * w + 1] * rstd * g1 * bfhi(sw[w])); }
-        *(u32x4*)(YA + off) = (u32x4){ow[0], ow[1], ow[2], ow[3]}; *(u32x4*)(YA + off + 8) = (u32x4){ow[4], ow[5], ow[6], ow[7]};
-    }
-}
-
-#define MFMA32(a, b, c) __builtin_amdgcn_mfma_f32_32x32x16_bf16((a), (b), (c), 0, 0, 0)
-DI void scan_item(LAS unsigned char* lds, const bf16_t* Q, const bf16_t* Z, const bf16_t* Iv, bf16_t* O, const float* lbraw, int layer, int b, int h, int dir, int dvq) {
-    const int tid = opaque_tid(), lane = tid & 63, wave = __builtin_amdgcn_readfirstlane(tid >> 6);
-    const int r = lane & 31, hh = lane >> 5, j = tid >> 3, cgp = tid & 7;
-    LAS float* LF = (LAS float*)(lds); LAS float* GG = (LAS float*)(lds + 32768);
-    LAS bf16_t* QS = (LAS bf16_t*)(lds + 65536);
-    LAS bf16_t* KS = (LAS bf16_t*)(lds + 82944);
-    LAS bf16_t* KT = (LAS bf16_t*)(lds + 100352);
-    LAS bf16_t* VT = (LAS bf16_t*)(lds + 118784);
-    LAS bf16_t* PS = (LAS bf16_t*)(lds + 123392);
-    LAS bf16_t* ST = (LAS bf16_t*)(lds + 132608);
-    LAS float* LBF = (LAS float*)(lds + 141312); LAS float* OML = LBF + 128;
-    __syncthreads();
-    if (tid < 128) {
-        float v[4], mx = -1e30f;
-#pragma unroll
-        for (int l = 0; l < 4; ++l) { v[l] = lbraw[l * 2048 + tid]; mx = fmaxf(mx, v[l]); }
-        float den = 0.f;
-#pragma unroll
-        for (int l = 0; l < 4; ++l) { v[l] = __expf(v[l] - mx); den += v[l]; }
-        float lb = 0.f;
-#pragma unroll
-        for (int l = 1; l < 4; ++l) if (l <= layer) lb += v[l];
-        lb = lb / den;
-        LBF[tid] = fmaxf(lb, 1e-20f); OML[tid] = 1.0f - lb;
-    }
-    const size_t rowbase = (size_t)b * SEQ;
-    const int coloff = h * 128 + 16 * cgp, vcol = h * 128 + dvq * 32 + 4 * cgp;
-    u32x4 qv0, qv1, zv0, zv1; u32x2 vv;
-    {
-        const int c0 = dir ? 63 : 0; const size_t row = rowbase + c0 * 64 + (dir ? 63 - j : j);
-        qv0 = *(const u32x4*)(Q + row * D + coloff); qv1 = *(const u32x4*)(Q + row * D + coloff + 8);
-        zv0 = *(const u32x4*)(Z + row * D + coloff); zv1 = *(const u32x4*)(Z + row * D + coloff + 8);
-        vv = *(const u32x2*)(Iv + row * D + vcol);
-    }
-    __syncthreads();
-    f32x16 S;
-#pragma unroll
-    for (int i = 0; i < 16; ++i) S[i] = 0.f;
-    for (int st = 0; st < 64; ++st) {
-        const int c = dir ? 63 - st : st;
-        float kk[16];
-        {
-            f32x4 lf4[4];
-            const unsigned zw[8] = {zv0.x, zv0.y, zv0.z, zv0.w, zv1.x, zv1.y, zv1.z, zv1.w};
-#pragma unroll
-            for (int q4 = 0; q4 < 4; ++q4) {
-                const f32x4 lb4 = *(const LAS f32x4*)(LBF + 16 * cgp + 4 * q4), om4 = *(const LAS f32x4*)(OML + 16 * cgp + 4 * q4);
-#pragma unroll
-                for (int e4 = 0; e4 < 4; ++e4) { const int idx = 4 * q4 + e4; const unsigned w = zw[idx >> 1];
-                    float z = (idx & 1) ? bfhi(w) : bflo(w); z = fminf(fmaxf(z, -30.f), 30.f);
-                    const float e = fexp2(-z * LOG2E), sg = frcp(1.0f + e);
-                    const float f = lb4[e4] + om4[e4] * sg; kk[idx] = om4[e4] * e * sg; lf4[q4][e4] = __builtin_amdgcn_logf(f); }
-                *(LAS f32x4*)(LF + j * 128 + 16 * cgp + 4 * q4) = lf4[q4];
-            }
-        }
-        __syncthreads();
-        {
-            const int ch = tid & 127, qt = wave >> 1; float s = 0.f;
-            for (int blk = 0; blk <= qt; ++blk) {
-                float v[16];
-#pragma unroll
-                for (int i = 0; i < 16; ++i) v[i] = LF[(16 * blk + i) * 128 + ch];
-#pragma unroll
-                for (int i = 0; i < 16; ++i) { s += v[i]; v[i] = s; }
-                if (blk == qt) {
-#pragma unroll
-                    for (int i = 0; i < 16; ++i) GG[(16 * blk + i) * 128 + ch] = v[i];
-                }
-            }
-        }
-        __syncthreads();
-        {
-            const unsigned qw[8] = {qv0.x, qv0.y, qv0.z, qv0.w, qv1.x, qv1.y, qv1.z, qv1.w};
-            unsigned qo[8], ko[8];
-#pragma unroll
-            for (int q4 = 0; q4 < 4; ++q4) {
-                const f32x4 g4 = *(const LAS f32x4*)(GG + j * 128 + 16 * cgp + 4 * q4), r4 = *(const LAS f32x4*)(GG + 31 * 128 + 16 * cgp + 4 * q4);
-                float qt_[4], kt_[4];
-#pragma unroll
-                for (int e4 = 0; e4 < 4; ++e4) { const int idx = 4 * q4 + e4; const unsigned w = qw[idx >> 1]; const float qf = (idx & 1) ? bfhi(w) : bflo(w);
-                    const float dq = g4[e4] - r4[e4];
-                    qt_[e4] = qf * fexp2(fminf(dq, 100.f)); kt_[e4] = kk[idx] * fexp2(fminf(-dq, 100.f)); }
-                qo[2 * q4] = pk2(qt_[0], qt_[1]); qo[2 * q4 + 1] = pk2(qt_[2], qt_[3]); ko[2 * q4] = pk2(kt_[0], kt_[1]); ko[2 * q4 + 1] = pk2(kt_[2], kt_[3]);
-            }
-            *(LAS u32x4*)(QS + j * 136 + 16 * cgp) = (u32x4){qo[0], qo[1], qo[2], qo[3]}; *(LAS u32x4*)(QS + j * 136 + 16 * cgp + 8) = (u32x4){qo[4], qo[5], qo[6], qo[7]};
-            *(LAS u32x4*)(KS + j * 136 + 16 * cgp) = (u32x4){ko[0], ko[1], ko[2], ko[3]}; *(LAS u32x4*)(KS + j * 136 + 16 * cgp + 8) = (u32x4){ko[4], ko[5], ko[6], ko[7]};
-#pragma unroll
-            for (int w = 0; w < 8; ++w) { KT[(16 * cgp + 2 * w) * 72 + j] = (bf16_t)(ko[w] & 0xffffu); KT[(16 * cgp + 2 * w + 1) * 72 + j] = (bf16_t)(ko[w] >> 16); }
-            VT[(4 * cgp + 0) * 72 + j] = (bf16_t)(vv.x & 0xffffu); VT[(4 * cgp + 1) * 72 + j] = (bf16_t)(vv.x >> 16);
-            VT[(4 * cgp + 2) * 72 + j] = (bf16_t)(vv.y & 0xffffu); VT[(4 * cgp + 3) * 72 + j] = (bf16_t)(vv.y >> 16);
-            if (st < 63) {
-                const int cn = dir ? c - 1 : c + 1; const size_t row = rowbase + cn * 64 + (dir ? 63 - j : j);
-                qv0 = *(const u32x4*)(Q + row * D + coloff); qv1 = *(const u32x4*)(Q + row * D + coloff + 8);
-                zv0 = *(const u32x4*)(Z + row * D + coloff); zv1 = *(const u32x4*)(Z + row * D + coloff + 8);
-                vv = *(const u32x2*)(Iv + row * D + vcol);
-            }
-        }
-        __syncthreads();
-        if (wave < 4) {
-            const int d = 32 * wave + r;
-            const float g31 = GG[31 * 128 + d], g63 = GG[63 * 128 + d];
-            const float e1 = fexp2(g31), e2 = fexp2(g63 - g31);
-#pragma unroll
-            for (int i = 0; i < 16; ++i) { S[i] *= e1; }
-#pragma unroll
-            for (int i = 0; i < 16; i += 2) { const unsigned p = pk2(S[i], S[i + 1]); const int v0 = (i & 3) + 8 * (i >> 2) + 4 * hh;
-                ST[v0 * 136 + d] = (bf16_t)(p & 0xffffu); ST[(v0 + 1) * 136 + d] = (bf16_t)(p >> 16); }
-#pragma unroll
-            for (int ks = 0; ks < 4; ++ks) { const bf16x8 a = *(const LAS bf16x8*)(VT + r * 72 + 16 * ks + 8 * hh), bb = *(const LAS bf16x8*)(KT + d * 72 + 16 * ks + 8 * hh); S = MFMA32(a, bb, S); }
-#pragma unroll
-            for (int i = 0; i < 16; ++i) S[i] *= e2;
-        } else if (wave < 7) {
-            const int tm = (wave == 6) ? 1 : 0, tn = (wave == 4) ? 0 : 1;
-            f32x16 acc;
-#pragma unroll
-            for (int i = 0; i < 16; ++i) acc[i] = 0.f;
-#pragma unroll
-            for (int ks = 0; ks < 8; ++ks) { const bf16x8 a = *(const LAS bf16x8*)(KS + (32 * tm + r) * 136 + 16 * ks + 8 * hh), bb = *(const LAS bf16x8*)(QS + (32 * tn + r) * 136 + 16 * ks + 8 * hh); acc = MFMA32(a, bb, acc); }
-            const int t = 32 * tn + r;
-#pragma unroll
-            for (int g = 0; g < 4; ++g) { const int s0 = 32 * tm + 8 * g + 4 * hh;
-                const float p0 = (s0 + 0 <= t) ? acc[4 * g + 0] : 0.f, p1 = (s0 + 1 <= t) ? acc[4 * g + 1] : 0.f, p2 = (s0 + 2 <= t) ? acc[4 * g + 2] : 0.f, p3 = (s0 + 3 <= t) ? acc[4 * g + 3] : 0.f;
-                *(LAS u32x2*)(PS + t * 72 + s0) = (u32x2){pk2(p0, p1), pk2(p2, p3)}; }
-        }
-        __syncthreads();
-        if (wave == 4 || wave == 5) {
-            const int tn = wave - 4;
-            f32x16 acc;
-#pragma unroll
-            for (int i = 0; i < 16; ++i) acc[i] = 0.f;
-#pragma unroll
-            for (int ks = 0; ks < 4; ++ks) { if (ks < 2 * (tn + 1)) { const bf16x8 a = *(const LAS bf16x8*)(VT + r * 72 + 16 * ks + 8 * hh), bb = *(const LAS bf16x8*)(PS + (32 * tn + r) * 72 + 16 * ks + 8 * hh); acc = MFMA32(a, bb, acc); } }
-#pragma unroll
-            for (int ks = 0; ks < 8; ++ks) { const bf16x8 a = *(const LAS bf16x8*)(ST + r * 136 + 16 * ks + 8 * hh), bb = *(const LAS bf16x8*)(QS + (32 * tn + r) * 136 + 16 * ks + 8 * hh); acc = MFMA32(a, bb, acc); }
-            const int jj = 32 * tn + r; const size_t row = rowbase + c * 64 + (dir ? 63 - jj : jj);
-            bf16_t* op = O + row * D + h * 128 + dvq * 32 + 4 * hh;
-#pragma unroll
-            for (int g = 0; g < 4; ++g) *(u32x2*)(op + 8 * g) = (u32x2){pk2(acc[4 * g], acc[4 * g + 1]), pk2(acc[4 * g + 2], acc[4 * g + 3])};
-        }
-    }
-}
-
-DI void spatial_item(LAS unsigned char* lds, const bf16_t* GV, bf16_t* UG, const float* ln_w, const float* ln_b, const float* w_s, const float* b_s, int b, int n) {
-    const int tid = opaque_tid(), lane = tid & 63, wave = __builtin_amdgcn_readfirstlane(tid >> 6);
-    const int r = lane & 31, hh = lane >> 5;
-    LAS f32x2* STAT = (LAS f32x2*)(lds);
-    LAS bf16_t* VL = (LAS bf16_t*)(lds + 1024);
-    LAS bf16_t* WS = (LAS bf16_t*)(lds + 1024 + 34816);
-    const size_t rowbase = (size_t)b * SEQ + (size_t)n * 128;
-    __syncthreads();
-    for (int i = 0; i < 16; ++i) {
-        const int s = wave * 16 + i; const bf16_t* p = GV + (rowbase + s) * D + 16 * lane;
+        const bf16_t* p = GV + (size_t)m * D + 16 * lane;
         const u32x4 a0 = *(const u32x4*)p, a1 = *(const u32x4*)(p + 8);
         const unsigned aw[8] = {a0.x, a0.y, a0.z, a0.w, a1.x, a1.y, a1.z, a1.w};
         float s1 = 0.f, s2 = 0.f;
@@ -545,12 +508,92 @@
         for (int w = 0; w < 8; ++w) { const float x0 = bflo(aw[w]), x1 = bfhi(aw[w]); s1 += x0 + x1; s2 += x0 * x0 + x1 * x1; }
         s1 = wave_sum(s1); s2 = wave_sum(s2);
         const float mean = s1 * (1.0f / D), var = fmaxf(s2 * (1.0f / D) - mean * mean, 0.f);
-        if (lane == 0) STAT[s] = (f32x2){mean, rsqrtf(var + 1e-5f)};
-    }
+        if (lane == 0) STATS[m] = (f32x2){mean, rsqrtf(var + 1e-5f)};
+    }
+}
+DI void phase_s2(bf16_t* X, const float* AC, int G) {
+    const int tid = opaque_tid();
+    for (int gid = blockIdx.x * 512 + tid; gid < 64 * 2048; gid += G * 512) {
+        const int seq = gid >> 11, e = gid & 2047, d0 = (e & 15) * 8, dir = seq & 1;
+        bf16_t* xp = X + (size_t)seq * 64 * 16384 + (size_t)(e >> 4) * 128 + d0;
+        const float* ap = AC + (size_t)seq * 64 * 128 + d0;
+        float S[8];
+#pragma unroll
+        for (int i = 0; i < 8; ++i) S[i] = 0.f;
+        for (int st = 0; st < 64; st += 4) {
+            u32x4 dv[4]; f32x4 a0[4], a1[4];
+#pragma unroll
+            for (int u = 0; u < 4; ++u) { const int c = dir ? 63 - (st + u) : st + u; dv[u] = *(const u32x4*)(xp + (size_t)c * 16384); a0[u] = *(const f32x4*)(ap + c * 128); a1[u] = *(const f32x4*)(ap + c * 128 + 4); }
+#pragma unroll
+            for (int u = 0; u < 4; ++u) { const int c = dir ? 63 - (st + u) : st + u;
+                *(u32x4*)(xp + (size_t)c * 16384) = (u32x4){pk2(S[0], S[1]), pk2(S[2], S[3]), pk2(S[4], S[5]), pk2(S[6], S[7])};
+                S[0] = a0[u].x * S[0] + bflo(dv[u].x); S[1] = a0[u].y * S[1] + bfhi(dv[u].x); S[2] = a0[u].z * S[2] + bflo(dv[u].y); S[3] = a0[u].w * S[3] + bfhi(dv[u].y);
+                S[4] = a1[u].x * S[4] + bflo(dv[u].z); S[5] = a1[u].y * S[5] + bfhi(dv[u].z); S[6] = a1[u].z * S[6] + bflo(dv[u].w); S[7] = a1[u].w * S[7] + bfhi(dv[u].w); }
+        }
+    }
+}
+struct S3Regs { u32x4 x[8], q[8]; };
+DI void s3_load(S3Regs& R, const bf16_t* QH, const bf16_t* X, int it, int dir, int ts, int vt, int lane) {
+    const int c = it & 63, h = (it >> 6) & 7, b = it >> 9;
+    const bf16_t* xp = X + ((size_t)((b * 8 + h) * 2 + dir) * 64 + c) * 16384 + (size_t)(32 * vt) * 128 + 8 * lane;
+    const bf16_t* qp = QH + (size_t)dir * ARR + ((size_t)b * SEQ + c * 64 + 32 * ts + (lane >> 4)) * D + h * 128 + 8 * (lane & 15);
+#pragma unroll
+    for (int k = 0; k < 8; ++k) { R.x[k] = *(const u32x4*)(xp + 512 * k); R.q[k] = *(const u32x4*)(qp + (size_t)(4 * k) * D); }
+}
+DI void phase_s3(LAS unsigned char* lds, const bf16_t* QH, const bf16_t* O, const bf16_t* X, const bf16_t* SGA, const float* gw_, bf16_t* YA, int G) {
+    const int tid = opaque_tid(), lane = tid & 63, wave = __builtin_amdgcn_readfirstlane(tid >> 6);
+    const int r = lane & 31, hh = lane >> 5, ts = wave >> 2, vt = wave & 3;
+    LAS bf16_t* XW = (LAS bf16_t*)(lds + wave * 17408);
+    LAS bf16_t* QW = XW + 32 * 136;
+    LAS float* SS = (LAS float*)(lds + 8 * 17408);
+    S3Regs R;
+    int it = blockIdx.x;
+    if (it < 2048) s3_load(R, QH, X, it, 0, ts, vt, lane);
     __syncthreads();
-    for (int g = 0; g < 8; ++g) {
+    for (; it < 2048; it += G) {
+        const int c = it & 63, h = (it >> 6) & 7, b = it >> 9;
+        const size_t row = (size_t)b * SEQ + c * 64 + 32 * ts + r;
+        f32x16 acc;
+#pragma unroll
+        for (int i = 0; i < 16; ++i) acc[i] = 0.f;
+#pragma unroll
+        for (int dir = 0; dir < 2; ++dir) {
+#pragma unroll
+            for (int k = 0; k < 8; ++k) { const int id = 64 * k + lane; *(LAS u32x4*)(XW + (id >> 4) * 136 + 8 * (id & 15)) = R.x[k]; *(LAS u32x4*)(QW + (id >> 4) * 136 + 8 * (id & 15)) = R.q[k]; }
+            if (dir == 0) s3_load(R, QH, X, it, 1, ts, vt, lane); else if (it + G < 2048) s3_load(R, QH, X, it + G, 0, ts, vt, lane);
+#pragma unroll
+            for (int ks = 0; ks < 8; ++ks) { const bf16x8 a = *(const LAS bf16x8*)(XW + r * 136 + 16 * ks + 8 * hh), bb = *(const LAS bf16x8*)(QW + r * 136 + 16 * ks + 8 * hh); acc = MFMA32(a, bb, acc); }
+        }
+        const size_t ooff = row * D + h * 128 + 32 * vt + 4 * hh;
+        float o[16]; float ss = 0.f;
+#pragma unroll
+        for (int g = 0; g < 4; ++g) { const u32x2 f = *(const u32x2*)(O + ooff + 8 * g), bk = *(const u32x2*)(O + ARR + ooff + 8 * g);
+            o[4 * g] = acc[4 * g] + bflo(f.x) + bflo(bk.x); o[4 * g + 1] = acc[4 * g + 1] + bfhi(f.x) + bfhi(bk.x); o[4 * g + 2] = acc[4 * g + 2] + bflo(f.y) + bflo(bk.y); o[4 * g + 3] = acc[4 * g + 3] + bfhi(f.y) + bfhi(bk.y); }
+#pragma unroll
+        for (int i = 0; i < 16; ++i) ss += o[i] * o[i];
+        ss += __shfl_xor(ss, 32);
+        __syncthreads();
+        if (hh == 0) SS[(32 * ts + r) * 4 + vt] = ss;
+        __syncthreads();
+        const f32x4 s4 = *(const LAS f32x4*)(SS + (32 * ts + r) * 4);
+        const float rstd = rsqrtf((s4.x + s4.y + s4.z + s4.w) * (1.0f / 128.0f) + 1e-6f);
+#pragma unroll
+        for (int g = 0; g < 4; ++g) { const u32x2 sg = *(const u32x2*)(SGA + ooff + 8 * g); const f32x4 gv = *(const f32x4*)(gw_ + 32 * vt + 8 * g + 4 * hh);
+            *(u32x2*)(YA + ooff + 8 * g) = (u32x2){pk2(o[4 * g] * rstd * gv.x * bflo(sg.x), o[4 * g + 1] * rstd * gv.y * bfhi(sg.x)), pk2(o[4 * g + 2] * rstd * gv.z * bflo(sg.y), o[4 * g + 3] * rstd * gv.w * bfhi(sg.y))}; }
+    }
+}
+
+DI void phase_spatial(LAS unsigned char* lds, const bf16_t* GV, bf16_t* UG, const f32x2* STATS, const float* ln_w, const float* ln_b, const float* w_s, const float* b_s, int G) {
+    const int tid = opaque_tid(), lane = tid & 63, wave = __builtin_amdgcn_readfirstlane(tid >> 6);
+    const int r = lane & 31, hh = lane >> 5;
+    LAS bf16_t* VL = (LAS bf16_t*)(lds);
+    LAS bf16_t* WS = (LAS bf16_t*)(lds + 34816);
+    for (int it = blockIdx.x; it < 1024; it += G) {
+        const int g = it & 7, n = (it >> 3) & 31, b = it >> 8;
+        const size_t rowbase = (size_t)b * SEQ + (size_t)n * 128;
+        __syncthreads();
         {
-            const int s = tid >> 2, cq = tid & 3; const f32x2 st = STAT[s];
+            const int s = tid >> 2, cq = tid & 3; const f32x2 st = STATS[rowbase + s];
             const bf16_t* p = GV + (rowbase + s) * D + 128 * g + 32 * cq;
 #pragma unroll
             for (int q = 0; q < 4; ++q) { const u32x4 a = *(const u32x4*)(p + 8 * q); const unsigned aw[4] = {a.x, a.y, a.z, a.w};
@@ -559,8 +602,8 @@
                 const float wv[8] = {w0.x, w0.y, w0.z, w0.w, w1.x, w1.y, w1.z, w1.w}, bv[8] = {c0.x, c0.y, c0.z, c0.w, c1.x, c1.y, c1.z, c1.w};
 #pragma unroll
                 for (int w = 0; w < 4; ++w) { const float y0 = (bflo(aw[w]) - st.x) * st.y * wv[2 * w] + bv[2 * w], y1 = (bfhi(aw[w]) - st.x) * st.y * wv[2 * w + 1] + bv[2 * w + 1];
-                    const unsigned pk = pk2(y0, y1); const int c = 32 * cq + 8 * q + 2 * w;
-                    VL[c * 136 + s] = (bf16_t)(pk & 0xffffu); VL[(c + 1) * 136 + s] = (bf16_t)(pk >> 16); } }
+                    const unsigned pk = pk2(y0, y1); const int cc = 32 * cq + 8 * q + 2 * w;
+                    VL[cc * 136 + s] = (bf16_t)(pk & 0xffffu); VL[(cc + 1) * 136 + s] = (bf16_t)(pk >> 16); } }
             const int t = tid >> 2, sq = tid & 3; const float* wp = w_s + ((size_t)g * 128 + t) * 128 + 32 * sq;
 #pragma unroll
             for (int q = 0; q < 4; ++q) { const f32x4 x0 = *(const f32x4*)(wp + 8 * q), x1 = *(const f32x4*)(wp + 8 * q + 4);
@@ -584,12 +627,11 @@
                     *(u32x2*)(up + 8 * q) = (u32x2){pk2(bflo(uw.x) * (acc[4 * q] + bias), bfhi(uw.x) * (acc[4 * q + 1] + bias)), pk2(bflo(uw.y) * (acc[4 * q + 2] + bias), bfhi(uw.y) * (acc[4 * q + 3] + bias))}; }
             }
         }
-        __syncthreads();
     }
 }
 
 struct Args { const float* in[13]; float* out; unsigned char* ws; int ph_lo, ph_hi; };
-constexpr int NPH = 46;
+constexpr int NPH = 4 * 13 + 1;
 
 __global__ void __launch_bounds__(512, 2) mega(Args a) {
     extern __shared__ __attribute__((aligned(16))) unsigned char shm[];
@@ -599,8 +641,8 @@
     unsigned char* ws = a.ws;
     const float* x0 = a.in[0];
     bf16_t* Hb = (bf16_t*)(ws + WS_H); bf16_t* out9 = (bf16_t*)(ws + WS_OUT9);
-    bf16_t* Qb = out9, *ZFb = out9 + ARR, *ZBb = out9 + 2 * ARR, *Ib = out9 + 3 * ARR, *SGAb = out9 + 4 * ARR, *UGb = out9 + 5 * ARR, *GVb = out9 + 6 * ARR, *SMAb = out9 + 7 * ARR, *SMBb = out9 + 8 * ARR;
-    bf16_t* OFb = (bf16_t*)(ws + WS_OF); bf16_t* OBb = (bf16_t*)(ws + WS_OB);
+    bf16_t* Qb = out9, *ZFb = out9 + ARR, *Ib = out9 + 3 * ARR, *SGAb = out9 + 4 * ARR, *UGb = out9 + 5 * ARR, *GVb = out9 + 6 * ARR, *SMAb = out9 + 7 * ARR, *SMBb = out9 + 8 * ARR;
+    bf16_t* OFb = (bf16_t*)(ws + WS_OF); bf16_t* Xb = (bf16_t*)(ws + WS_X); float* ACb = (float*)(ws + WS_AC); f32x2* STb = (f32x2*)(ws + WS_ST);
     bf16_t* MGb = Qb;
     volatile LAS unsigned* bst = (volatile LAS unsigned*)(lds + LDS_BYTES - 16);
     if (threadIdx.x < 4) bst[threadIdx.x] = 0u;
@@ -610,41 +652,52 @@
     for (int ph = a.ph_lo; ph < a.ph_hi; ++ph) {
         if (ph == a.ph_lo + 1) { grid.sync(); xb = xcd_barrier_post((unsigned*)ws, bst); }
         else if (ph > a.ph_lo + 1) xcd_barrier(xb);
-        if (ph == 0) { phase_prep(lds, a.in[2], a.in[9], a.in[10], a.in[11], ws, G); continue; }
         if (ph == NPH - 1) { phase_final(a.out, a.in[12], M_ALL, G); continue; }
-        const int q = ph - 1, l = q / 11, rr = q % 11;
+        const int l = ph / 13, rr = ph % 13;
         const float* xin = (l == 0) ? x0 : a.out;
-        if (rr == 0) { phase_rms_bf16(xin, a.in[1] + l * D, Hb, M_ALL, G); continue; }
-        const int hf = (rr - 1) / 5, k = (rr - 1) % 5;
+        if (rr == 0) {
+            phase_prep(lds, a.in[2] + (size_t)l * D * NIN, a.in[9] + (size_t)l * D * D, a.in[10] + (size_t)l * D * D, a.in[11] + (size_t)l * D * D, ws, G);
+            phase_rms_bf16(xin, a.in[1] + l * D, Hb, M_ALL, G);
+            if (blk == 0) {
+                float* LBT = (float*)(ws + WS_LBT);
+                for (int i = threadIdx.x; i < 2048; i += 512) { const float* lp = a.in[3] + i;
+                    const float v0 = lp[0], v1 = lp[2048], v2 = lp[4096], v3 = lp[6144], mx = fmaxf(fmaxf(v0, v1), fmaxf(v2, v3));
+                    const float e0 = __expf(v0 - mx), e1 = __expf(v1 - mx), e2 = __expf(v2 - mx), e3 = __expf(v3 - mx);
+                    float lb = 0.f; if (l >= 1) lb += e1; if (l >= 2) lb += e2; if (l >= 3) lb += e3;
+                    lb = lb / (e0 + e1 + e2 + e3);
+                    LBT[(i >> 10) * 2048 + (i & 1023)] = fmaxf(lb, 1e-20f); LBT[(i >> 10) * 2048 + 1024 + (i & 1023)] = 1.0f - lb; }
+            }
+            continue;
+        }
+        const int hf = (rr - 1) / 6, k = (rr - 1) % 6;
         bf16_t* Hh = Hb + (size_t)hf * ARR;
         if (k == 0) {
-            pg8::Gemm g{Hh, Hh, (const bf16_t*)(ws + WS_WIN) + (size_t)l * NIN * D, (const bf16_t*)(ws + WS_WIN) + (size_t)l * NIN * D, D};
+            pg8::Gemm g{Hh, Hh, (const bf16_t*)(ws + WS_WIN), (const bf16_t*)(ws + WS_WIN), D};
             pg8::Order S; S.init(MH, NIN, G, blk, 0);
             EpiInProj E{out9};
             pg8::gemm_phase<EpiInProj>(lds, g, S, E);
         } else if (k == 1) {
-            for (int it = blk; it < 256; it += G) {
-                const int xcd = it & 7, idx = it >> 3, grp = xcd * 8 + (idx >> 2), dvq = idx & 3;
-                const int b = grp >> 4, h = (grp >> 1) & 7, dir = grp & 1;
-                scan_item(lds, Qb, dir ? ZBb : ZFb, Ib, dir ? OBb : OFb, a.in[3] + dir * 1024 + h * 128, l, b, h, dir, dvq);
-            }
-            for (int it = blk; it < 128; it += G)
-                spatial_item(lds, GVb, UGb, a.in[5] + l * D, a.in[6] + l * D, a.in[7] + (size_t)l * 8 * 128 * 128, a.in[8] + l * 8 * 128, it >> 5, it & 31);
+            phase_lnstats(GVb, STb, G);
+            phase_s1(lds, Qb, ZFb, Ib, OFb, Xb, ACb, (const float*)(ws + WS_LBT), G);
         } else if (k == 2) {
-            phase_ya(OFb, OBb, SGAb, a.in[4] + l * 128, Hh, G);
+            phase_s2(Xb, ACb, G);
+            phase_spatial(lds, GVb, UGb, STb, a.in[5] + l * D, a.in[6] + l * D, a.in[7] + (size_t)l * 8 * 128 * 128, a.in[8] + l * 8 * 128, G);
         } else if (k == 3) {
-            pg8::Gemm g{Hh, UGb, (const bf16_t*)(ws + WS_WA) + (size_t)l * D * D, (const bf16_t*)(ws + WS_WB) + (size_t)l * D * D, D};
+            phase_s3(lds, ZFb, OFb, Xb, SGAb, a.in[4] + l * 128, Hh, G);
+        } else if (k == 4) {
+            pg8::Gemm g{Hh, UGb, (const bf16_t*)(ws + WS_WA), (const bf16_t*)(ws + WS_WB), D};
             pg8::Order S; S.init(MH, D, G, blk, 1);
             EpiProjAB E{SMAb, SMBb, MGb};
             pg8::gemm_phase<EpiProjAB>(lds, g, S, E);
         } else {
-            pg8::Gemm g{MGb, MGb, (const bf16_t*)(ws + WS_WO) + (size_t)l * D * D, (const bf16_t*)(ws + WS_WO) + (size_t)l * D * D, D};
+            pg8::Gemm g{MGb, MGb, (const bf16_t*)(ws + WS_WO), (const bf16_t*)(ws + WS_WO), D};
             pg8::Order S; S.init(MH, D, G, blk, 0);
             EpiResid E{xin + (size_t)hf * ARR, a.out + (size_t)hf * ARR};
             pg8::gemm_phase<EpiResid>(lds, g, S, E);
         }
     }
 }
+
 
 extern "C" void kernel_launch(void* const* d_in, const int* in_sizes, int n_in, void* d_out, int out_size, void* d_ws, size_t ws_size, hipStream_t stream) {
     static int grid = 0;
```

Measured after the change: 6.876 ms. -6.8%, faster.
